# Performance work log

Measured on AMD Instinct MI355X. Metric: run time of the kernel, lower is better.

The kernel has to match this reference:

```python
"""Hybrid streaming encoder (chunk-causal), one inference step over DEPTH=4 interleaved layers.

Layer i uses token mixer (i mod 2): even layers = differential attention (Diff-Transformer) with a
shared T5 relative-position bias under the block-causal chunk mask; odd layers = multi-scale trailing
pooling mixer (PoolFormer style, windows 2/4/8/16 on four channel groups). Every layer is followed by a
squared-ReLU MLP. Every sub-layer uses sandwich RMSNorm (pre and post); the post-norm output is added to
the residual. 16 learned meta tokens are prepended; they only see themselves, so their hidden states are a
function of the weights alone: they are computed once by a meta-only pass, shared by both request groups,
and pinned (always visible) in the later-chunk group.

Inputs:
  x_prompt   (BATCH, SEQ, D_MODEL)        first SEQ frames of BATCH new streams
  x_sample   (DEC_BATCH, DEC_SEQ, D_MODEL) next frames of DEC_BATCH running streams
  cache_k, cache_v (N_ATTN_LAYERS, DEC_BATCH, PAST_LEN, N_HEADS, 2*HEAD_DIM)  rolling K/V rows
  state_pool (N_POOL_LAYERS, DEC_BATCH, POOL_STATE, D_MODEL)  last 15 pooling-mixer input rows
  weights (see setup_inputs)
Returns (y_prompt, y_sample, k_prompt, v_prompt, pool_prompt, k_sample, v_sample, pool_sample):
  y_prompt    (BATCH, SEQ, D_MODEL)
  y_sample    (DEC_BATCH, DEC_SEQ, D_MODEL)
  k_prompt, v_prompt (N_ATTN_LAYERS, BATCH, N_META+SEQ, N_HEADS, 2*HEAD_DIM)  meta rows first
  pool_prompt (N_POOL_LAYERS, BATCH, POOL_STATE, D_MODEL)
  k_sample, v_sample (N_ATTN_LAYERS, DEC_BATCH, DEC_SEQ, N_HEADS, 2*HEAD_DIM)
  pool_sample (N_POOL_LAYERS, DEC_BATCH, POOL_STATE, D_MODEL)
"""
import math
import jax, jax.numpy as jnp
from jax import lax

D_MODEL = 1024
BATCH = 8
SEQ = 8192
DEPTH = 4
DEC_BATCH = 8
DEC_SEQ = 64
PAST_LEN = 1024

CHUNK = 64
N_META = 16
N_HEADS = 8
HEAD_DIM = 64
HD2 = 2 * HEAD_DIM
ATTN_WIDTH = N_HEADS * HD2
N_BUCKETS = 32
MAX_DISTANCE = 128
POOL_WINDOWS = (2, 4, 8, 16)
N_POOL_GROUPS = len(POOL_WINDOWS)
POOL_GROUP = D_MODEL // N_POOL_GROUPS
POOL_STATE = max(POOL_WINDOWS) - 1
D_FF = 4 * D_MODEL
N_ATTN_LAYERS = (DEPTH + 1) // 2
N_POOL_LAYERS = DEPTH // 2
Q_BLOCK = 128
EPS = 1e-6
SUBLN_EPS = 1e-5
NEG_INF = -1e30


def rms_norm(x, g, eps=EPS):
    xf = x.astype(jnp.float32)
    y = xf * lax.rsqrt(jnp.mean(xf * xf, axis=-1, keepdims=True) + eps)
    return (y * g.astype(jnp.float32)).astype(x.dtype)


def t5_bucket(rel):
    nb = N_BUCKETS // 2
    max_exact = nb // 2
    ret = jnp.where(rel > 0, nb, 0)
    n = jnp.abs(rel)
    nf = jnp.maximum(n, 1).astype(jnp.float32)
    large = max_exact + (jnp.log(nf / max_exact) / math.log(MAX_DISTANCE / max_exact)
                         * (nb - max_exact)).astype(jnp.int32)
    large = jnp.minimum(large, nb - 1)
    return ret + jnp.where(n < max_exact, n, large)


def rel_bias(q_pos, k_pos, table):
    bucket = t5_bucket(k_pos[None, :] - q_pos[:, None])
    return jnp.transpose(table[bucket].astype(jnp.float32), (2, 0, 1))


def diff_lambda(lq1, lk1, lq2, lk2, lam_init):
    f32 = lambda a: a.astype(jnp.float32)
    return (jnp.exp(jnp.sum(f32(lq1) * f32(lk1))) - jnp.exp(jnp.sum(f32(lq2) * f32(lk2)))
            + lam_init)


def qkv_proj(h, w_qkv):
    B, L, _ = h.shape
    qkv = jnp.einsum('bld,de->ble', h, w_qkv).reshape(B, L, 3, N_HEADS, HD2)
    return qkv[:, :, 0], qkv[:, :, 1], qkv[:, :, 2]


def diff_attend(q, k, v, bias, mask, lam, subln_g, lam_init):
    scale = HEAD_DIM ** -0.5
    s1 = jnp.einsum('bqhd,bkhd->bhqk', q[..., :HEAD_DIM], k[..., :HEAD_DIM]).astype(jnp.float32) * scale + bias
    s2 = jnp.einsum('bqhd,bkhd->bhqk', q[..., HEAD_DIM:], k[..., HEAD_DIM:]).astype(jnp.float32) * scale + bias
    s1 = jnp.where(mask, s1, NEG_INF)
    s2 = jnp.where(mask, s2, NEG_INF)
    p = jax.nn.softmax(s1, axis=-1) - lam * jax.nn.softmax(s2, axis=-1)
    o = jnp.einsum('bhqk,bkhd->bqhd', p.astype(v.dtype), v)
    o = rms_norm(o, subln_g, SUBLN_EPS) * (1.0 - lam_init)
    B, Lq = q.shape[:2]
    return o.reshape(B, Lq, ATTN_WIDTH)


def attend_rows(q, k_new, v_new, prev_k, prev_v, prev_pos, pos0, lam, subln_g, lam_init, rel_table):
    B, L = q.shape[:2]
    P = prev_k.shape[1]
    k_all = jnp.concatenate([jnp.broadcast_to(prev_k, (B,) + prev_k.shape[1:]), k_new], axis=1)
    v_all = jnp.concatenate([jnp.broadcast_to(prev_v, (B,) + prev_v.shape[1:]), v_new], axis=1)
    k_pos = jnp.concatenate([prev_pos.astype(jnp.int32), pos0 + jnp.arange(L, dtype=jnp.int32)])
    k_chunk = jnp.concatenate([jnp.full((P,), -1, jnp.int32), jnp.arange(L, dtype=jnp.int32) // CHUNK])

    def block(q_blk, start):
        idx = start + jnp.arange(q_blk.shape[1], dtype=jnp.int32)
        mask = k_chunk[None, :] <= (idx // CHUNK)[:, None]
        bias = rel_bias(pos0 + idx, k_pos, rel_table)
        return diff_attend(q_blk, k_all, v_all, bias, mask, lam, subln_g, lam_init)

    if L > Q_BLOCK:
        nblk = L // Q_BLOCK
        qb = q.reshape(B, nblk, Q_BLOCK, N_HEADS, HD2).swapaxes(0, 1)
        o = lax.map(lambda a: block(a[0], a[1] * Q_BLOCK), (qb, jnp.arange(nblk, dtype=jnp.int32)))
        return o.swapaxes(0, 1).reshape(B, L, ATTN_WIDTH)
    return block(q, 0)


def pool_mix(ext, n_prev, w_pool, scale):
    B, T, _ = ext.shape
    h = ext[:, n_prev:]
    L = T - n_prev
    c = jnp.cumsum(ext.astype(jnp.float32), axis=1)
    cnt = jnp.arange(1, T + 1, dtype=jnp.float32)[None, :, None]
    means = []
    for g, w in enumerate(POOL_WINDOWS):
        cg = c[..., g * POOL_GROUP:(g + 1) * POOL_GROUP]
        lower = jnp.pad(cg, ((0, 0), (w, 0), (0, 0)))[:, :T]
        means.append((cg - lower) / jnp.minimum(cnt, w))
    pooled = jnp.concatenate(means, axis=-1)[:, n_prev:]
    d = (pooled - h.astype(jnp.float32)).astype(ext.dtype).reshape(B, L, N_POOL_GROUPS, POOL_GROUP)
    y = jnp.einsum('blgc,gce->blge', d, w_pool).reshape(B, L, D_MODEL)
    return y * scale


def sq_relu_mlp(h, w_up, w_down):
    u = jnp.einsum('bld,df->blf', h, w_up)
    return jnp.einsum('blf,fd->bld', jnp.square(jax.nn.relu(u)), w_down)


def trunk(x, prev_k, prev_v, prev_pos, pos0, pool_prev, state_only_last,
          rel_table, norm_mix_pre, norm_mix_post, norm_ffn_pre, norm_ffn_post,
          w_qkv, lambda_q1, lambda_k1, lambda_q2, lambda_k2, subln_g, w_o,
          w_pool, pool_scale, w_up, w_down):
    ks, vs, tails = [], [], []
    for i in range(DEPTH):
        h = rms_norm(x, norm_mix_pre[i])
        last_state_only = state_only_last and i == DEPTH - 1
        if i % 2 == 0:
            a = i // 2
            q, k, v = qkv_proj(h, w_qkv[a])
            ks.append(k)
            vs.append(v)
            if last_state_only:
                break
            lam_init = 0.8 - 0.6 * math.exp(-0.3 * i)
            lam = diff_lambda(lambda_q1[a], lambda_k1[a], lambda_q2[a], lambda_k2[a], lam_init)
            o = attend_rows(q, k, v, prev_k[a], prev_v[a], prev_pos, pos0, lam, subln_g[a], lam_init, rel_table)
            y = jnp.einsum('ble,ed->bld', o, w_o[a])
        else:
            p = i // 2
            prev = pool_prev[p]
            ext = jnp.concatenate([jnp.broadcast_to(prev, (h.shape[0],) + prev.shape[1:]), h], axis=1)
            tails.append(ext[:, -POOL_STATE:])
            if last_state_only:
                break
            y = pool_mix(ext, prev.shape[1], w_pool[p], pool_scale[p])
        x = x + rms_norm(y, norm_mix_post[i])
        x = x + rms_norm(sq_relu_mlp(rms_norm(x, norm_ffn_pre[i]), w_up[i], w_down[i]), norm_ffn_post[i])
    return x, ks, vs, tails


def setup_inputs(seed: int = 0) -> dict:
    key = jax.random.key(seed)
    ks = jax.random.split(key, 24)
    n = lambda k, s, sc: jax.random.normal(k, s, jnp.float32) * sc
    return {
        "x_prompt": n(ks[0], (BATCH, SEQ, D_MODEL), 1.0),
        "x_sample": n(ks[1], (DEC_BATCH, DEC_SEQ, D_MODEL), 1.0),
        "cache_k": n(ks[2], (N_ATTN_LAYERS, DEC_BATCH, PAST_LEN, N_HEADS, HD2), 1.0),
        "cache_v": n(ks[3], (N_ATTN_LAYERS, DEC_BATCH, PAST_LEN, N_HEADS, HD2), 1.0),
        "state_pool": n(ks[4], (N_POOL_LAYERS, DEC_BATCH, POOL_STATE, D_MODEL), 1.0),
        "meta_tokens": n(ks[5], (N_META, D_MODEL), 1.0),
        "rel_bias_table": n(ks[6], (N_BUCKETS, N_HEADS), 0.5),
        "norm_mix_pre": 1.0 + n(ks[7], (DEPTH, D_MODEL), 0.05),
        "norm_mix_post": 1.0 + n(ks[8], (DEPTH, D_MODEL), 0.05),
        "norm_ffn_pre": 1.0 + n(ks[9], (DEPTH, D_MODEL), 0.05),
        "norm_ffn_post": 1.0 + n(ks[10], (DEPTH, D_MODEL), 0.05),
        "w_qkv": n(ks[11], (N_ATTN_LAYERS, D_MODEL, 3 * ATTN_WIDTH), D_MODEL ** -0.5),
        "lambda_q1": n(ks[12], (N_ATTN_LAYERS, HEAD_DIM), 0.1),
        "lambda_k1": n(ks[13], (N_ATTN_LAYERS, HEAD_DIM), 0.1),
        "lambda_q2": n(ks[14], (N_ATTN_LAYERS, HEAD_DIM), 0.1),
        "lambda_k2": n(ks[15], (N_ATTN_LAYERS, HEAD_DIM), 0.1),
        "subln_g": 1.0 + n(ks[16], (N_ATTN_LAYERS, HD2), 0.05),
        "w_o": n(ks[17], (N_ATTN_LAYERS, ATTN_WIDTH, D_MODEL), ATTN_WIDTH ** -0.5),
        "w_pool": n(ks[18], (N_POOL_LAYERS, N_POOL_GROUPS, POOL_GROUP, POOL_GROUP), POOL_GROUP ** -0.5),
        "pool_scale": 1.0 + n(ks[19], (N_POOL_LAYERS, D_MODEL), 0.1),
        "w_up": n(ks[20], (DEPTH, D_MODEL, D_FF), D_MODEL ** -0.5),
        "w_down": n(ks[21], (DEPTH, D_FF, D_MODEL), D_FF ** -0.5),
    }


def reference(x_prompt, x_sample, cache_k, cache_v, state_pool, meta_tokens, rel_bias_table,
              norm_mix_pre, norm_mix_post, norm_ffn_pre, norm_ffn_post, w_qkv,
              lambda_q1, lambda_k1, lambda_q2, lambda_k2, subln_g, w_o, w_pool, pool_scale,
              w_up, w_down):
    weights = (rel_bias_table, norm_mix_pre, norm_mix_post, norm_ffn_pre, norm_ffn_post,
               w_qkv, lambda_q1, lambda_k1, lambda_q2, lambda_k2, subln_g, w_o,
               w_pool, pool_scale, w_up, w_down)
    mdt = meta_tokens.dtype

    empty_kv = [jnp.zeros((1, 0, N_HEADS, HD2), mdt) for _ in range(N_ATTN_LAYERS)]
    empty_pool = [jnp.zeros((1, 0, D_MODEL), mdt) for _ in range(N_POOL_LAYERS)]
    _, meta_k, meta_v, meta_tail = trunk(meta_tokens[None], empty_kv, empty_kv,
                                         jnp.zeros((0,), jnp.int32), 0, empty_pool, True, *weights)

    y_prompt, k_p, v_p, tail_p = trunk(x_prompt, meta_k, meta_v, jnp.arange(N_META, dtype=jnp.int32),
                                       N_META, meta_tail, False, *weights)

    past = cache_k.shape[2]
    bd = x_sample.shape[0]
    prev_k_s = [jnp.concatenate([jnp.broadcast_to(meta_k[a], (bd,) + meta_k[a].shape[1:]), cache_k[a]], axis=1)
                for a in range(N_ATTN_LAYERS)]
    prev_v_s = [jnp.concatenate([jnp.broadcast_to(meta_v[a], (bd,) + meta_v[a].shape[1:]), cache_v[a]], axis=1)
                for a in range(N_ATTN_LAYERS)]
    prev_pos_s = jnp.concatenate([jnp.arange(N_META, dtype=jnp.int32) - N_META,
                                  jnp.arange(past, dtype=jnp.int32)])
    y_sample, k_s, v_s, tail_s = trunk(x_sample, prev_k_s, prev_v_s, prev_pos_s, past,
                                       [state_pool[p] for p in range(N_POOL_LAYERS)], False, *weights)

    bp = x_prompt.shape[0]
    k_prompt = jnp.stack([jnp.concatenate([jnp.broadcast_to(meta_k[a], (bp,) + meta_k[a].shape[1:]), k_p[a]], axis=1)
                          for a in range(N_ATTN_LAYERS)])
    v_prompt = jnp.stack([jnp.concatenate([jnp.broadcast_to(meta_v[a], (bp,) + meta_v[a].shape[1:]), v_p[a]], axis=1)
                          for a in range(N_ATTN_LAYERS)])
    pool_prompt = jnp.stack(tail_p)
    k_sample = jnp.stack(k_s)
    v_sample = jnp.stack(v_s)
    pool_sample = jnp.stack(tail_s)
    return (y_prompt, y_sample, k_prompt, v_prompt, pool_prompt, k_sample, v_sample, pool_sample)
```

## Files before the change

kernel.hip:

```cpp
#include <hip/hip_runtime.h>
#include <hip/hip_cooperative_groups.h>
#include <hip/hip_bf16.h>
#include <cstdio>
#include <cstdint>
namespace cg = cooperative_groups;
namespace pg8 {
#define PG8_LAS __attribute__((address_space(3)))
typedef unsigned short bf16_t;
typedef short bf16x8 __attribute__((ext_vector_type(8)));
typedef float f32x4 __attribute__((ext_vector_type(4)));
typedef unsigned u32x4 __attribute__((ext_vector_type(4)));
constexpr int BM = 256, BK = 64, HALF = 128, HTB = HALF * BK * 2  , STAGE_BYTES = 8 * HTB, NXCD = 8, WGM = 8;

__host__ __device__ __forceinline__ int lds_byte(int r, int c) { const int st = (r >> 4) * 2 + (c >> 5), rr = r & 15, cc = c & 31, ob = rr * 64 + cc * 2; return st * 1024 + (ob ^ (((ob >> 9) & 1) << 5)); }
__host__ __device__ __forceinline__ void stage_rc(int b, int& R, int& C) { const int st = b / 1024, sb = b % 1024, swz = sb ^ (((sb >> 9) & 1) << 5); R = (st >> 1) * 16 + swz / 64; C = (st & 1) * 32 + (swz % 64) / 2; }
__host__ __device__ __forceinline__ int perm32(int rho) { const int n = rho >> 4, i = rho & 15; return 8 * (i >> 2) + 4 * n + (i & 3); }

struct Unit { int pm, pn; };
struct Gemm { const bf16_t* A; const bf16_t* Bt; int M, N, K, lda, ldb, acs; };

struct StaticOrder {
    int nM, nN, nwg, G, c;
    __host__ __device__ void init(int M, int N, int G_, int c_) { nM = M / BM; nN = N / BM; nwg = nM * nN; G = G_; c = c_; }
    __host__ __device__ bool next(int i, Unit& u) const {
        const long L = (long)i * G + c; if (L >= nwg) return false;
        int wgid = (int)L; { const int q = nwg / NXCD, r = nwg % NXCD, xcd = wgid % NXCD, off = wgid / NXCD; wgid = (xcd < r ? xcd * (q + 1) : r * (q + 1) + (xcd - r) * q) + off; }
        const int nig = WGM * nN, gid = wgid / nig, fm = gid * WGM, gsz = (nM - fm) < WGM ? (nM - fm) : WGM;
        u.pm = fm + ((wgid % nig) % gsz); u.pn = (wgid % nig) / gsz; return true;
    }
    __device__ __forceinline__ void a_ready(const Unit&) const {}
    __device__ __forceinline__ void done(const Unit&) const {}
};

__device__ __forceinline__ unsigned cvt_pk_bf16(float lo, float hi) { unsigned r; asm volatile("v_cvt_pk_bf16_f32 %0, %1, %2" : "=v"(r) : "v"(lo), "v"(hi)); return r; }
template <int ACT  > struct EpiBf16 {
    static constexpr bool PERM = true, AFTER_DRAIN = false;
    bf16_t* O; int ldc;
    __device__ __forceinline__ void operator()(const f32x4 (&acc)[2][2][4][2], const Unit& u, int wr, int wc, int fr, int fq) const {
        asm volatile("" : "+v"(fr), "+v"(fq));
        const int row0 = u.pm * BM + wr * 64 + fr; const int col0 = u.pn * BM + wc * 32 + 8 * fq;
#pragma unroll
        for (int ai = 0; ai < 2; ++ai)
#pragma unroll
            for (int m = 0; m < 4; ++m) { bf16_t* rowp = O + (size_t)(row0 + ai * HALF + m * 16) * ldc + col0;
#pragma unroll
                for (int bj = 0; bj < 2; ++bj) { f32x4 v0 = acc[ai][bj][m][0], v1 = acc[ai][bj][m][1];
                    if (ACT == 2) {
#pragma unroll
                        for (int e = 0; e < 4; ++e) { float a = fmaxf(v0[e], 0.f), b = fmaxf(v1[e], 0.f); v0[e] = a * a; v1[e] = b * b; } }
                    u32x4 w; w.x = cvt_pk_bf16(v0[0], v0[1]); w.y = cvt_pk_bf16(v0[2], v0[3]); w.z = cvt_pk_bf16(v1[0], v1[1]); w.w = cvt_pk_bf16(v1[2], v1[3]);
                    *(u32x4*)(rowp + bj * HALF) = w; } }
    }
};
struct EpiQKV {
    static constexpr bool PERM = true, AFTER_DRAIN = false;
    unsigned char* ws; float* out; int a;
    __device__ __forceinline__ void operator()(const f32x4 (&acc)[2][2][4][2], const Unit& u, int wr, int wc, int fr, int fq) const {
        const size_t MiB_ = 1u << 20;
        asm volatile("" : "+v"(fr), "+v"(fq));
        const int t3 = u.pn >> 2; const int colb = (u.pn & 3) * 256 + wc * 32 + 8 * fq;
        bf16_t* X; float* Fp = nullptr; int rbase, jump = 0, s0 = 0; float sc = 1.f;
        if (t3 == 0) { X = (bf16_t*)(ws + 213 * MiB_); rbase = u.pm * BM; sc = 0.125f * 1.4426950408889634f; }
        else if (u.pm < 256) { const int b = u.pm >> 5; rbase = b * 8208 + 16 + (u.pm & 31) * 256; X = (bf16_t*)(ws + (t3 == 1 ? 473 : 602) * MiB_);
            Fp = out + (t3 == 1 ? (size_t)67633152 : (size_t)202113024) + (size_t)a * 8 * 8208 * 1024 + (size_t)rbase * 1024; }
        else if (u.pm < 258) { s0 = (u.pm - 256) * 256; rbase = 1040 + s0; jump = 1040; X = (bf16_t*)(ws + (t3 == 1 ? 731 : 767) * MiB_) + (size_t)a * (9 * MiB_);
            Fp = out + (t3 == 1 ? (size_t)336838656 : (size_t)337887232) + (size_t)a * 512 * 1024 + (size_t)s0 * 1024; }
        else { rbase = 0; X = (bf16_t*)(ws + (t3 == 1 ? 803 : 804) * MiB_); Fp = (float*)(ws + (t3 == 1 ? 1323 : 1324) * MiB_); }
#pragma unroll
        for (int ai = 0; ai < 2; ++ai)
#pragma unroll
            for (int m = 0; m < 4; ++m) { const int rit = ai * HALF + wr * 64 + m * 16 + fr;
                bf16_t* xr = X + (unsigned)((rbase + rit + ((s0 + rit) >> 6) * jump) * 1024 + colb); float* fr_ = Fp + (unsigned)(rit * 1024 + colb);
#pragma unroll
                for (int bj = 0; bj < 2; ++bj) { const f32x4 v0 = acc[ai][bj][m][0], v1 = acc[ai][bj][m][1]; const f32x4 s0v = v0 * sc, s1v = v1 * sc;
                    u32x4 w; w.x = cvt_pk_bf16(s0v[0], s0v[1]); w.y = cvt_pk_bf16(s0v[2], s0v[3]); w.z = cvt_pk_bf16(s1v[0], s1v[1]); w.w = cvt_pk_bf16(s1v[2], s1v[3]);
                    *(u32x4*)(xr + bj * HALF) = w;
                    if (t3 != 0) { *(f32x4*)(fr_ + bj * HALF) = v0; *(f32x4*)(fr_ + bj * HALF + 4) = v1; } } }
    }
};
template <class Epi, class Sched, bool ALIGN_EPI = false, bool SP2 = false>
__device__ __forceinline__ void gemm_phase(PG8_LAS unsigned char* lds, const Gemm g, const Sched& S, const Epi& E) {
    int tid_ = threadIdx.x; asm volatile("" : "+v"(tid_));
    const int tid = tid_, wid = __builtin_amdgcn_readfirstlane(tid >> 6), lane = tid & 63, wr = wid >> 2, wc = wid & 3, fr = lane & 15, fq = lane >> 4;
    const int K = g.K, nt = K / BK;
    unsigned voffA[2], voffB[2];
#pragma unroll
    for (int i = 0; i < 2; ++i) { int R, C; stage_rc(tid * 16 + i * 8192, R, C); const int Rb = Epi::PERM ? ((R & ~31) + perm32(R & 31)) : R;
        voffA[i] = (unsigned)(R * g.lda + C) * 2u; voffB[i] = (unsigned)(Rb * g.ldb + C) * 2u; }
    const size_t kstep = (size_t)(BK * 2);
    const size_t hstepA = (size_t)HALF * g.lda * 2, hstepB = (size_t)HALF * g.ldb * 2;
    const size_t tstepA = 2 * hstepA, tstepB = 2 * hstepB;
    const unsigned ldsw = (unsigned)wid * 1024u;
    const int aoff = lds_byte(wr * 64 + fr, fq * 8), boff = lds_byte(wc * 32 + fr, fq * 8);
#define PG8_SA(b, h) (((b) * 2 + (h)) * HTB)
#define PG8_SB(b, h) ((4 + (b) * 2 + (h)) * HTB)
#define PG8_STAGE(bufoff, gbase, voff) do { _Pragma("unroll") for (int _i = 0; _i < 2; ++_i) \
        __builtin_amdgcn_global_load_lds((const unsigned*)((const char*)(gbase) + (voff)[_i]), (PG8_LAS unsigned*)(lds + (bufoff) + ldsw + _i * 8192), 16, 0, 0); } while (0)
#define PG8_LDA(dst, b, h) do { _Pragma("unroll") for (int m = 0; m < 4; ++m) _Pragma("unroll") for (int k = 0; k < 2; ++k) dst[m][k] = *(const PG8_LAS bf16x8*)(lds + PG8_SA(b, h) + aoff + m * 2048 + k * 1024); } while (0)
#define PG8_LDB(dst, b, h) do { _Pragma("unroll") for (int n = 0; n < 2; ++n) _Pragma("unroll") for (int k = 0; k < 2; ++k) dst[n][k] = *(const PG8_LAS bf16x8*)(lds + PG8_SB(b, h) + boff + n * 2048 + k * 1024); } while (0)
#define PG8_MMA(ai, bj, At, Bt) do { __builtin_amdgcn_s_setprio(1); _Pragma("unroll") for (int m = 0; m < 4; ++m) _Pragma("unroll") for (int n = 0; n < 2; ++n) _Pragma("unroll") for (int k = 0; k < 2; ++k) \
        acc[ai][bj][m][n] = __builtin_amdgcn_mfma_f32_16x16x32_bf16(Bt[n][k], At[m][k], acc[ai][bj][m][n], 0, 0, 0); __builtin_amdgcn_s_setprio(0); } while (0)
#define PG8_WAIT_V(n) asm volatile("s_waitcnt vmcnt(" #n ")" ::: "memory")
#define PG8_WAIT_L(n) asm volatile("s_waitcnt lgkmcnt(" #n ")" ::: "memory")
#define PG8_BAR __builtin_amdgcn_s_barrier()
#define PG8_SCHED __builtin_amdgcn_sched_barrier(0)
    Unit cur, nxt; int ui = 0;
    if (!S.next(0, cur)) return;
    f32x4 acc[2][2][4][2];
#pragma unroll
    for (int a = 0; a < 2; ++a)
#pragma unroll
        for (int b = 0; b < 2; ++b)
#pragma unroll
            for (int m = 0; m < 4; ++m)
#pragma unroll
                for (int n = 0; n < 2; ++n) acc[a][b][m][n] = (f32x4){0.f, 0.f, 0.f, 0.f};
    bf16x8 At[4][2], B0[2][2], B1[2][2];
    const char* cA = (const char*)g.A + (size_t)cur.pm * tstepA + (size_t)cur.pn * g.acs; const char* cB = (const char*)g.Bt + (size_t)cur.pn * tstepB;
    S.a_ready(cur);
    if constexpr (SP2) {
        PG8_STAGE(PG8_SB(0, 0), cB, voffB); PG8_STAGE(PG8_SB(0, 1), cB + hstepB, voffB); PG8_STAGE(PG8_SA(0, 0), cA, voffA); PG8_STAGE(PG8_SA(0, 1), cA + hstepA, voffA);
        if (wr == 1) PG8_BAR;
        PG8_WAIT_V(2); PG8_BAR;
        PG8_STAGE(PG8_SB(1, 0), cB + kstep, voffB); PG8_STAGE(PG8_SA(1, 0), cA + kstep, voffA); PG8_STAGE(PG8_SB(1, 1), cB + hstepB + kstep, voffB);
        PG8_WAIT_V(6); PG8_BAR;
    } else {
        PG8_STAGE(PG8_SB(0, 0), cB, voffB); PG8_STAGE(PG8_SA(0, 0), cA, voffA); PG8_STAGE(PG8_SB(0, 1), cB + hstepB, voffB); PG8_STAGE(PG8_SA(0, 1), cA + hstepA, voffA);
        if (wr == 1) PG8_BAR;
        PG8_WAIT_V(4); PG8_BAR;
        PG8_STAGE(PG8_SB(1, 0), cB + kstep, voffB); PG8_STAGE(PG8_SA(1, 0), cA + kstep, voffA); PG8_STAGE(PG8_SB(1, 1), cB + hstepB + kstep, voffB);
        PG8_WAIT_V(6); PG8_BAR;
    }
    for (;;) {
        const bool has_next = S.next(ui + 1, nxt);
        const char* nA = has_next ? (const char*)g.A + (size_t)nxt.pm * tstepA + (size_t)nxt.pn * g.acs : cA; const char* nB = has_next ? (const char*)g.Bt + (size_t)nxt.pn * tstepB : cB;
        for (int t = 0; t < nt; t += 2) {
            const bool last = (t == nt - 2);
            const char* a1 = cA + (size_t)(t + 1) * kstep;
            const char* a2 = last ? nA : cA + (size_t)(t + 2) * kstep; const char* b2 = last ? nB : cB + (size_t)(t + 2) * kstep;
            const char* a3 = a2 + kstep; const char* b3 = b2 + kstep;
            if (last && has_next) S.a_ready(nxt);
            if constexpr (SP2) {
            PG8_LDB(B0, 0, 0); PG8_LDB(B1, 0, 1); PG8_SCHED; PG8_LDA(At, 0, 0); PG8_STAGE(PG8_SA(1, 1), a1 + hstepA, voffA);
            PG8_WAIT_V(8); PG8_WAIT_L(0); PG8_BAR; PG8_MMA(0, 0, At, B0); PG8_MMA(0, 1, At, B1); PG8_BAR; PG8_SCHED;
            PG8_LDA(At, 0, 1); PG8_STAGE(PG8_SB(0, 0), b2, voffB); PG8_STAGE(PG8_SB(0, 1), b2 + hstepB, voffB); PG8_STAGE(PG8_SA(0, 0), a2, voffA);
            PG8_WAIT_V(8); PG8_WAIT_L(0); PG8_BAR; PG8_MMA(1, 0, At, B0); PG8_MMA(1, 1, At, B1); PG8_BAR; PG8_SCHED;
            PG8_LDB(B0, 1, 0); PG8_LDB(B1, 1, 1); PG8_SCHED; PG8_LDA(At, 1, 0); PG8_STAGE(PG8_SA(0, 1), a2 + hstepA, voffA);
            PG8_WAIT_V(8); PG8_WAIT_L(0); PG8_BAR; PG8_MMA(0, 0, At, B0); PG8_MMA(0, 1, At, B1); PG8_BAR; PG8_SCHED;
            PG8_LDA(At, 1, 1); PG8_STAGE(PG8_SB(1, 0), b3, voffB); PG8_STAGE(PG8_SB(1, 1), b3 + hstepB, voffB); PG8_STAGE(PG8_SA(1, 0), a3, voffA);
            PG8_WAIT_V(8); PG8_WAIT_L(0); PG8_BAR; PG8_MMA(1, 0, At, B0); PG8_MMA(1, 1, At, B1); PG8_BAR; PG8_SCHED;
            } else {
            PG8_LDB(B0, 0, 0); PG8_SCHED; PG8_LDA(At, 0, 0); PG8_STAGE(PG8_SA(1, 1), a1 + hstepA, voffA);
            PG8_WAIT_L(8); PG8_BAR; PG8_WAIT_L(0); PG8_MMA(0, 0, At, B0); PG8_BAR; PG8_SCHED;
            PG8_LDB(B1, 0, 1); PG8_STAGE(PG8_SB(0, 0), b2, voffB);
            PG8_BAR; PG8_WAIT_L(0); PG8_MMA(0, 1, At, B1); PG8_BAR;
            PG8_LDA(At, 0, 1); PG8_STAGE(PG8_SA(0, 0), a2, voffA);
            PG8_BAR; PG8_WAIT_L(0); PG8_MMA(1, 0, At, B0); PG8_BAR; PG8_SCHED;
            PG8_STAGE(PG8_SB(0, 1), b2 + hstepB, voffB);
            PG8_WAIT_V(6); PG8_BAR; PG8_MMA(1, 1, At, B1); PG8_BAR;
            PG8_LDB(B0, 1, 0); PG8_SCHED; PG8_LDA(At, 1, 0); PG8_STAGE(PG8_SA(0, 1), a2 + hstepA, voffA);
            PG8_WAIT_L(8); PG8_BAR; PG8_WAIT_L(0); PG8_MMA(0, 0, At, B0); PG8_BAR; PG8_SCHED;
            PG8_LDB(B1, 1, 1); PG8_STAGE(PG8_SB(1, 0), b3, voffB);
            PG8_BAR; PG8_WAIT_L(0); PG8_MMA(0, 1, At, B1); PG8_BAR;
            PG8_LDA(At, 1, 1); PG8_STAGE(PG8_SA(1, 0), a3, voffA);
            PG8_BAR; PG8_WAIT_L(0); PG8_MMA(1, 0, At, B0); PG8_BAR; PG8_SCHED;
            PG8_STAGE(PG8_SB(1, 1), b3 + hstepB, voffB);
            PG8_WAIT_V(6); PG8_BAR; PG8_MMA(1, 1, At, B1); PG8_BAR;
            }
        }
        if constexpr (ALIGN_EPI) { if (wr == 0) PG8_BAR; }
        if constexpr (!Epi::AFTER_DRAIN) { E(acc, cur, wr, wc, fr, fq); S.done(cur); }
        if (!has_next) break;
#pragma unroll
        for (int a = 0; a < 2; ++a)
#pragma unroll
            for (int b = 0; b < 2; ++b)
#pragma unroll
                for (int m = 0; m < 4; ++m)
#pragma unroll
                    for (int n = 0; n < 2; ++n) acc[a][b][m][n] = (f32x4){0.f, 0.f, 0.f, 0.f};
        cur = nxt; cA = nA; cB = nB; ++ui;
        if constexpr (ALIGN_EPI) { if (wr == 1) PG8_BAR; }
    }
    PG8_WAIT_V(0);
    if constexpr (!ALIGN_EPI) { if (wr == 0) PG8_BAR; }
    PG8_BAR;
    if constexpr (Epi::AFTER_DRAIN) { E.fused(acc, cur, wr, wc, fr, fq, lds, wid, lane); S.done(cur); }
#undef PG8_SA
#undef PG8_SB
#undef PG8_STAGE
#undef PG8_LDA
#undef PG8_LDB
#undef PG8_MMA
#undef PG8_WAIT_V
#undef PG8_WAIT_L
#undef PG8_BAR
#undef PG8_SCHED
}
}
#define LAS __attribute__((address_space(3)))
#define GAS __attribute__((address_space(1)))
typedef unsigned short bf16;
typedef unsigned u32x4 __attribute__((ext_vector_type(4)));
typedef unsigned u32x2 __attribute__((ext_vector_type(2)));
typedef float f32x4 __attribute__((ext_vector_type(4)));
typedef float f32x2 __attribute__((ext_vector_type(2)));
typedef float f32x16 __attribute__((ext_vector_type(16)));
typedef short bf16x8 __attribute__((ext_vector_type(8)));
typedef short s16x4 __attribute__((ext_vector_type(4)));
constexpr int D = 1024, FF = 4096, NH = 8;
constexpr int ROW_S = 65536, ROW_M = 66048, ROWS_VALID = 66064, MPAD = 66304;
constexpr int EXT_P = 8208, EXT_S = 1104;
constexpr float LOG2E = 1.4426950408889634f;
constexpr float QSCALE = 0.125f * LOG2E;
constexpr float EPS = 1e-6f, SUBLN_EPS = 1e-5f;
constexpr size_t OFF_YP = 0, OFF_YS = 67108864, OFF_KP = OFF_YS + 524288, OFF_VP = OFF_KP + 134479872, OFF_PP = OFF_VP + 134479872,
                 OFF_KS = OFF_PP + 245760, OFF_VS = OFF_KS + 1048576, OFF_PS = OFF_VS + 1048576, OUT_TOTAL = OFF_PS + 245760;
constexpr size_t MiB = 1u << 20;
constexpr size_t WS_WQKV = 1 * MiB, WS_WO = 13 * MiB, WS_WPOOL = 17 * MiB, WS_WUP = 18 * MiB, WS_WDN = 50 * MiB, WS_XM = 82 * MiB,
                 WS_XN = 83 * MiB, WS_QB = 213 * MiB, WS_YB = 343 * MiB, WS_KX = 473 * MiB, WS_VX = 602 * MiB, WS_KXS = 731 * MiB, WS_VXS = 767 * MiB,
                 WS_KXM = 803 * MiB, WS_VXM = 804 * MiB, WS_U = 805 * MiB, WS_MFK = 1323 * MiB, WS_MFV = 1324 * MiB, WS_END = 1325 * MiB;
constexpr size_t KXS_LAYER = 18 * MiB / 2;
constexpr int LDS_BYTES = 147456;
constexpr int NSTEPS = 27;
#ifndef ONE_LAUNCH
#define ONE_LAUNCH 1
#endif

__device__ __forceinline__ unsigned f2bf(float f) { unsigned u = __builtin_bit_cast(unsigned, f); return (u + 0x7fffu + ((u >> 16) & 1u)) >> 16; }
__device__ __forceinline__ unsigned pk2(float lo, float hi) { return f2bf(lo) | (f2bf(hi) << 16); }
__device__ __forceinline__ float bflo(unsigned w) { return __builtin_bit_cast(float, w << 16); }
__device__ __forceinline__ float bfhi(unsigned w) { return __builtin_bit_cast(float, w & 0xffff0000u); }
__device__ __forceinline__ float wave_sum(float v) {
#pragma unroll
    for (int o = 1; o < 64; o <<= 1) v += __shfl_xor(v, o);
    return v;
}

struct Args { const float* in[22]; float* out; unsigned char* ws; int lo, hi; };
typedef const __attribute__((address_space(4))) Args& ArgsRef;
struct Frame {
    LAS unsigned char* lds; int tid, lane, wave, vcu, G;
    float* out; unsigned char* ws;
};

__device__ __forceinline__ void transpose_item(const float* W, int K, int N, bf16* WT, LAS float* scr, int item, int lane, const float* nscale) {
    const int nblk = N / 32, kb = item / nblk, nb = item % nblk, k0 = 64 * kb, n0 = 32 * nb;
#pragma unroll 8
    for (int i = 0; i < 32; ++i) { const int kk = 2 * i + (lane >> 5); scr[kk * 33 + (lane & 31)] = W[(size_t)(k0 + kk) * N + n0 + (lane & 31)]; }
    asm volatile("s_waitcnt lgkmcnt(0)" ::: "memory");
    const int c = lane & 7;
#pragma unroll
    for (int j = 0; j < 4; ++j) { const int n = (lane >> 3) + 8 * j; const LAS float* s = scr + (8 * c) * 33 + n; const float sc = nscale ? nscale[n0 + n] : 1.f;
        u32x4 o; o.x = pk2(s[0 * 33] * sc, s[1 * 33] * sc); o.y = pk2(s[2 * 33] * sc, s[3 * 33] * sc); o.z = pk2(s[4 * 33] * sc, s[5 * 33] * sc); o.w = pk2(s[6 * 33] * sc, s[7 * 33] * sc);
        *(u32x4*)(WT + (size_t)(n0 + n) * K + k0 + 8 * c) = o; }
    asm volatile("s_waitcnt lgkmcnt(0)" ::: "memory");
}
__device__ __forceinline__ const float* xin_row(ArgsRef A, int row) {
    return row < ROW_S ? A.in[0] + (size_t)row * D : row < ROW_M ? A.in[1] + (size_t)(row - ROW_S) * D : A.in[5] + (size_t)(row - ROW_M) * D;
}
__device__ __forceinline__ float* xres_row(const Frame& F, int row) {
    return row < ROW_S ? F.out + OFF_YP + (size_t)row * D : row < ROW_M ? F.out + OFF_YS + (size_t)(row - ROW_S) * D : (float*)(F.ws + WS_XM) + (size_t)(row - ROW_M) * D;
}
__device__ __forceinline__ void prologue(ArgsRef A, Frame& F) {
    LAS float* scr = (LAS float*)(F.lds + F.wave * 16384);
    const int gw = F.vcu * 8 + F.wave, NGW = F.G * 8;
    constexpr int I_QKV = 16 * 96, I_O = 16 * 32, I_UP = 16 * 128, I_DN = 64 * 32, I_PL = 4 * 8;
    constexpr int NITEMS = 2 * I_QKV + 2 * I_O + 4 * I_UP + 4 * I_DN + 8 * I_PL;
    for (int it = gw; it < NITEMS; it += NGW) {
        int r = it;
        if (r < 2 * I_QKV) { const int a = r / I_QKV; transpose_item(A.in[11] + (size_t)a * D * 3072, D, 3072, (bf16*)(F.ws + WS_WQKV) + (size_t)a * 3072 * D, scr, r % I_QKV, F.lane, nullptr); continue; } r -= 2 * I_QKV;
        if (r < 2 * I_O) { const int a = r / I_O; transpose_item(A.in[17] + (size_t)a * D * D, D, D, (bf16*)(F.ws + WS_WO) + (size_t)a * D * D, scr, r % I_O, F.lane, nullptr); continue; } r -= 2 * I_O;
        if (r < 4 * I_UP) { const int i = r / I_UP; transpose_item(A.in[20] + (size_t)i * D * FF, D, FF, (bf16*)(F.ws + WS_WUP) + (size_t)i * D * FF, scr, r % I_UP, F.lane, nullptr); continue; } r -= 4 * I_UP;
        if (r < 4 * I_DN) { const int i = r / I_DN; transpose_item(A.in[21] + (size_t)i * D * FF, FF, D, (bf16*)(F.ws + WS_WDN) + (size_t)i * D * FF, scr, r % I_DN, F.lane, nullptr); continue; } r -= 4 * I_DN;
        { const int pg = r / I_PL; transpose_item(A.in[18] + (size_t)pg * 65536, 256, 256, (bf16*)(F.ws + WS_WPOOL) + (size_t)pg * 65536, scr, r % I_PL, F.lane, A.in[19] + pg * 256); }
    }
    for (int it = gw; it < 32768; it += NGW) {
        const int j = it & 1023, b = (it >> 10) & 7, kv = (it >> 13) & 1, a = it >> 14;
        const float* src = (kv ? A.in[3] : A.in[2]) + ((size_t)(a * 8 + b) * 1024 + j) * D;
        bf16* dst = (bf16*)(F.ws + (kv ? WS_VXS : WS_KXS)) + (size_t)a * KXS_LAYER + (size_t)(b * EXT_S + 16 + j) * D;
#pragma unroll
        for (int q = 0; q < 4; ++q) { const f32x4 v = *(const f32x4*)(src + 4 * F.lane + 256 * q); u32x2 w; w.x = pk2(v.x, v.y); w.y = pk2(v.z, v.w); *(u32x2*)(dst + 4 * F.lane + 256 * q) = w; }
    }
    const float* g = A.in[7];
    for (int row = gw; row < MPAD; row += NGW) {
        bf16* xn = (bf16*)(F.ws + WS_XN) + (size_t)row * D;
        if (row >= ROWS_VALID) {
#pragma unroll
            for (int q = 0; q < 4; ++q) *(u32x2*)(xn + 4 * F.lane + 256 * q) = (u32x2){0u, 0u};
            continue; }
        const float* x = xin_row(A, row); f32x4 v[4]; float ss = 0.f;
#pragma unroll
        for (int q = 0; q < 4; ++q) { v[q] = *(const f32x4*)(x + 4 * F.lane + 256 * q); ss += v[q].x * v[q].x + v[q].y * v[q].y + v[q].z * v[q].z + v[q].w * v[q].w; }
        const float r = 1.0f / sqrtf(wave_sum(ss) * (1.f / D) + EPS);
#pragma unroll
        for (int q = 0; q < 4; ++q) { const f32x4 gg = *(const f32x4*)(g + 4 * F.lane + 256 * q); u32x2 w; w.x = pk2(v[q].x * r * gg.x, v[q].y * r * gg.y); w.y = pk2(v[q].z * r * gg.z, v[q].w * r * gg.w);
            *(u32x2*)(xn + 4 * F.lane + 256 * q) = w; }
    }
}
__device__ __forceinline__ void fin_phase(ArgsRef A, Frame& F, bool from_inputs, const float* gpost, const float* gnext) {
    const int gw = F.vcu * 8 + F.wave, NGW = F.G * 8;
    const bf16* YB = (const bf16*)(F.ws + WS_YB);
    for (int row = gw; row < ROWS_VALID; row += NGW) {
        const bf16* y = YB + (size_t)row * D; const float* xi = from_inputs ? xin_row(A, row) : xres_row(F, row); float* xo = xres_row(F, row);
        f32x4 yv[4], xv[4]; float ss = 0.f;
#pragma unroll
        for (int q = 0; q < 4; ++q) { const u32x2 w = *(const u32x2*)(y + 4 * F.lane + 256 * q); yv[q] = (f32x4){bflo(w.x), bfhi(w.x), bflo(w.y), bfhi(w.y)};
            xv[q] = *(const f32x4*)(xi + 4 * F.lane + 256 * q); ss += yv[q].x * yv[q].x + yv[q].y * yv[q].y + yv[q].z * yv[q].z + yv[q].w * yv[q].w; }
        const float r = 1.0f / sqrtf(wave_sum(ss) * (1.f / D) + EPS); float s2 = 0.f;
#pragma unroll
        for (int q = 0; q < 4; ++q) { const f32x4 gg = *(const f32x4*)(gpost + 4 * F.lane + 256 * q); xv[q] = xv[q] + yv[q] * r * gg; *(f32x4*)(xo + 4 * F.lane + 256 * q) = xv[q];
            s2 += xv[q].x * xv[q].x + xv[q].y * xv[q].y + xv[q].z * xv[q].z + xv[q].w * xv[q].w; }
        if (gnext) { const float r2 = 1.0f / sqrtf(wave_sum(s2) * (1.f / D) + EPS); bf16* xn = (bf16*)(F.ws + WS_XN) + (size_t)row * D;
#pragma unroll
            for (int q = 0; q < 4; ++q) { const f32x4 gg = *(const f32x4*)(gnext + 4 * F.lane + 256 * q); u32x2 w; w.x = pk2(xv[q].x * r2 * gg.x, xv[q].y * r2 * gg.y); w.y = pk2(xv[q].z * r2 * gg.z, xv[q].w * r2 * gg.w);
                *(u32x2*)(xn + 4 * F.lane + 256 * q) = w; } }
    }
}
__device__ __forceinline__ f32x2 pool_h(ArgsRef A, const Frame& F, int grp, int b, int t, int col, int p) {
    const bf16* XN = (const bf16*)(F.ws + WS_XN);
    if (t >= 0) { const int row = grp == 0 ? b * 8192 + t : grp == 1 ? ROW_S + b * 64 + t : ROW_M + t; const unsigned w = *(const unsigned*)(XN + (size_t)row * D + col); return (f32x2){bflo(w), bfhi(w)}; }
    if (grp == 0) { const unsigned w = *(const unsigned*)(XN + (size_t)(ROW_M + 16 + t) * D + col); return (f32x2){bflo(w), bfhi(w)}; }
    if (grp == 1) return *(const f32x2*)(A.in[4] + ((size_t)(p * 8 + b) * 15 + 15 + t) * D + col);
    return (f32x2){0.f, 0.f};
}
__device__ __forceinline__ void pool_phase(ArgsRef A, Frame& F, int p) {
    bf16* DB = (bf16*)(F.ws + WS_QB);
    const int col = 2 * F.tid, w = 2 << (col >> 8);
    for (int it = F.vcu; it < 2065; it += F.G) {
        int grp, b, t0, nr;
        if (it < 2048) { grp = 0; b = it >> 8; t0 = (it & 255) * 32; nr = 32; } else if (it < 2064) { const int s = it - 2048; grp = 1; b = s >> 1; t0 = (s & 1) * 32; nr = 32; } else { grp = 2; b = 0; t0 = 0; nr = 16; }
        f32x2 sum = {0.f, 0.f};
        for (int j = 1; j < w; ++j) sum += pool_h(A, F, grp, b, t0 - j, col, p);
        for (int t = t0; t < t0 + nr; ++t) {
            const f32x2 cur = pool_h(A, F, grp, b, t, col, p); sum += cur;
            const float inv = 1.0f / (float)(grp == 2 ? min(t + 1, w) : w);
            const int row = grp == 0 ? b * 8192 + t : grp == 1 ? ROW_S + b * 64 + t : ROW_M + t;
            *(unsigned*)(DB + (size_t)row * D + col) = pk2(sum.x * inv - cur.x, sum.y * inv - cur.y);
            sum -= pool_h(A, F, grp, b, t - w + 1, col, p);
            if (grp == 0 && t >= 8177) *(f32x2*)(F.out + OFF_PP + ((size_t)(p * 8 + b) * 15 + (t - 8177)) * D + col) = cur;
            if (grp == 1 && t >= 49) *(f32x2*)(F.out + OFF_PS + ((size_t)(p * 8 + b) * 15 + (t - 49)) * D + col) = cur;
        }
    }
}

namespace att {
constexpr int KSTR = 272, VSTR = 320, KT = 64 * KSTR, VT = 64 * VSTR;
constexpr int OFF_K0 = 0, OFF_K1 = KT, OFF_V0 = 2 * KT, OFF_V1 = 2 * KT + VT, OFF_BT = 2 * KT + 2 * VT, OFF_GT = OFF_BT + 1024, XB = 16384;
static_assert(OFF_BT >= 4 * XB && OFF_GT + 512 <= 131072, "attention LDS map");
constexpr float NEG = -1e30f;
struct AUnit { const bf16* K; const bf16* V; const bf16* KM; const bf16* VM; bf16* Q; int P, L, x, h; };
__device__ __forceinline__ float swapmax(float v) { auto rr = __builtin_amdgcn_permlane32_swap(__float_as_uint(v), __float_as_uint(v), false, false); return fmaxf(__uint_as_float(rr[0]), __uint_as_float(rr[1])); }
__device__ __forceinline__ float swapsum(float v) { auto rr = __builtin_amdgcn_permlane32_swap(__float_as_uint(v), __float_as_uint(v), false, false); return __uint_as_float(rr[0]) + __uint_as_float(rr[1]); }
typedef __bf16 bf16x2_t __attribute__((ext_vector_type(2)));
__device__ __forceinline__ unsigned cvtpk(float lo, float hi) { f32x2 v = {lo, hi}; bf16x2_t b = __builtin_convertvector(v, bf16x2_t); return __builtin_bit_cast(unsigned, b); }
__device__ __forceinline__ s16x4 vtr(const LAS unsigned char* p) { return __builtin_bit_cast(s16x4, __builtin_amdgcn_ds_read_tr16_b64_v4i16((LAS s16x4*)p)); }
__device__ __forceinline__ bf16x8 pack8(const f32x16& S, int o) {
    u32x4 w; w.x = cvtpk(S[o], S[o + 1]); w.y = cvtpk(S[o + 2], S[o + 3]); w.z = cvtpk(S[o + 4], S[o + 5]); w.w = cvtpk(S[o + 6], S[o + 7]); return __builtin_bit_cast(bf16x8, w);
}

__device__ __forceinline__ void attn_unit(LAS unsigned char* lds, const AUnit& u, const float lam, const float lam_init, const float* relb, const float* subg) {
    int tid_ = threadIdx.x; asm volatile("" : "+v"(tid_));
    const int tid = tid_, lane = tid & 63, wid = __builtin_amdgcn_readfirstlane(tid >> 6), mp = wid >> 2, rg = wid & 3, q32 = lane & 31, hi = lane >> 5;
    LAS float* BT = (LAS float*)(lds + OFF_BT); LAS float* GT = (LAS float*)(lds + OFF_GT);
    if (tid < 256) { const int rel = tid - 128, n = rel < 0 ? -rel : rel;
        int bk = n < 8 ? n : n < 12 ? 8 : n < 16 ? 9 : n < 23 ? 10 : n < 32 ? 11 : n < 46 ? 12 : n < 64 ? 13 : n < 91 ? 14 : 15; if (rel > 0) bk += 16;
        BT[tid] = relb[bk * 8 + u.h] * LOG2E; }
    else if (tid < 384) GT[tid - 256] = subg[tid - 256] * (1.0f - lam_init);
    const int vrows = min(128, u.L - 128 * u.x);
    const bool active = rg * 32 < vrows;
    const int ch = rg >> 1;
    const int NTw = active ? (u.P + min((2 * u.x + ch + 1) * 64, u.L) + 48) >> 6 : 0;
    const int NT = (u.P + min((2 * u.x + 2) * 64, u.L) + 48) >> 6;
    const int eq0 = u.P + 128 * u.x + rg * 32, eq = eq0 + q32;
    bf16x8 qf[4];
    { const bf16* qp = u.Q + (size_t)(128 * u.x + rg * 32 + q32) * 1024 + u.h * 128 + mp * 64 + hi * 8;
#pragma unroll
      for (int d0 = 0; d0 < 4; ++d0) qf[d0] = active ? *(const bf16x8*)(qp + d0 * 16) : (bf16x8){0, 0, 0, 0, 0, 0, 0, 0}; }
    const int lrow = tid >> 3, lc = (tid & 7) * 2;
    const bf16* kg = u.K + (size_t)lrow * 1024 + u.h * 128 + lc * 8; const bf16* vg = u.V + (size_t)lrow * 1024 + u.h * 128 + lc * 8;
    const int kwo = lrow * KSTR + lc * 16, vwo = lrow * VSTR + lc * 16;
    const bf16* kg0 = lrow < 16 ? u.KM + (size_t)lrow * 1024 + u.h * 128 + lc * 8 : kg; const bf16* vg0 = lrow < 16 ? u.VM + (size_t)lrow * 1024 + u.h * 128 + lc * 8 : vg;
    u32x4 kr0 = *(const u32x4*)kg0, kr1 = *(const u32x4*)(kg0 + 8), vr0 = *(const u32x4*)vg0, vr1 = *(const u32x4*)(vg0 + 8);
    *(LAS u32x4*)(lds + OFF_K0 + kwo) = kr0; *(LAS u32x4*)(lds + OFF_K0 + kwo + 16) = kr1; *(LAS u32x4*)(lds + OFF_V0 + vwo) = vr0; *(LAS u32x4*)(lds + OFF_V0 + vwo + 16) = vr1;
    __syncthreads();
    const float c15 = BT[0];
    f32x16 O[4];
#pragma unroll
    for (int i = 0; i < 4; ++i)
#pragma unroll
        for (int r = 0; r < 16; ++r) O[i][r] = 0.f;
    float m = NEG, l = 0.f;
    const int kro = q32 * KSTR + mp * 128 + hi * 16;
    const int vro = (((lane & 15) >> 2) + 4 * hi) * VSTR + ((lane >> 4) & 1) * 32 + (lane & 3) * 8;
    for (int t = 0; t < NT; ++t) {
        const int cur = t & 1;
        if (t + 1 < NT) { const size_t go = (size_t)(t + 1) * 64 * 1024; kr0 = *(const u32x4*)(kg + go); kr1 = *(const u32x4*)(kg + go + 8); vr0 = *(const u32x4*)(vg + go); vr1 = *(const u32x4*)(vg + go + 8); }
        if (t < NTw) {
            const int k0 = t * 64; const bool near = (k0 + 154 > eq0); const bool last = (t == NTw - 1);
            const LAS unsigned char* kb = lds + (cur ? OFF_K1 : OFF_K0) + kro;
            f32x16 S0, S1; const float ini = near ? 0.f : c15;
#pragma unroll
            for (int r = 0; r < 16; ++r) { S0[r] = ini; S1[r] = ini; }
#pragma unroll
            for (int d0 = 0; d0 < 4; ++d0) { const bf16x8 kf0 = *(const LAS bf16x8*)(kb + d0 * 32), kf1 = *(const LAS bf16x8*)(kb + 32 * KSTR + d0 * 32);
                S0 = __builtin_amdgcn_mfma_f32_32x32x16_bf16(kf0, qf[d0], S0, 0, 0, 0); S1 = __builtin_amdgcn_mfma_f32_32x32x16_bf16(kf1, qf[d0], S1, 0, 0, 0); }
            if (near) { const int base = k0 - eq + 128 + 4 * hi;
#pragma unroll
                for (int r = 0; r < 16; ++r) { const int i0 = base + (r & 3) + 8 * (r >> 2); S0[r] += BT[min(max(i0, 0), 255)]; S1[r] += BT[min(max(i0 + 32, 0), 255)]; } }
            if (last) {
#pragma unroll
                for (int r = 0; r < 16; ++r) { if (r >= 8) S0[r] = NEG; S1[r] = NEG; } }
            float mx = fmaxf(S0[0], S1[0]);
#pragma unroll
            for (int r = 1; r < 16; ++r) mx = fmaxf(mx, fmaxf(S0[r], S1[r]));
            mx = swapmax(mx);
            if (__any(mx > m)) { const float mn = fmaxf(m, mx), al = __builtin_amdgcn_exp2f(m - mn); l *= al; m = mn;
#pragma unroll
                for (int i = 0; i < 4; ++i)
#pragma unroll
                    for (int r = 0; r < 16; ++r) O[i][r] *= al; }
            float ls = 0.f;
#pragma unroll
            for (int r = 0; r < 16; ++r) { S0[r] = __builtin_amdgcn_exp2f(S0[r] - m); S1[r] = __builtin_amdgcn_exp2f(S1[r] - m); ls += S0[r] + S1[r]; }
            l += ls;
            const LAS unsigned char* vb = lds + (cur ? OFF_V1 : OFF_V0) + vro;
#pragma unroll
            for (int ks = 0; ks < 4; ++ks) { const bf16x8 pb = pack8((ks < 2) ? S0 : S1, 8 * (ks & 1));
#pragma unroll
                for (int dvb = 0; dvb < 4; ++dvb) { const s16x4 a = vtr(vb + (16 * ks) * VSTR + dvb * 64), c = vtr(vb + (16 * ks + 8) * VSTR + dvb * 64);
                    const bf16x8 vf = (bf16x8){a[0], a[1], a[2], a[3], c[0], c[1], c[2], c[3]};
                    O[dvb] = __builtin_amdgcn_mfma_f32_32x32x16_bf16(vf, pb, O[dvb], 0, 0, 0); } }
        }
        if (t + 1 < NT) { const int ko = cur ? OFF_K0 : OFF_K1, vo = cur ? OFF_V0 : OFF_V1;
            *(LAS u32x4*)(lds + ko + kwo) = kr0; *(LAS u32x4*)(lds + ko + kwo + 16) = kr1; *(LAS u32x4*)(lds + vo + vwo) = vr0; *(LAS u32x4*)(lds + vo + vwo + 16) = vr1; }
        __syncthreads();
    }
    l = swapsum(l); const float inv = active ? 1.0f / l : 0.f;
    LAS float* xb = (LAS float*)(lds + rg * XB);
    if (mp == 1) { const float f = inv * lam;
#pragma unroll
        for (int i = 0; i < 4; ++i)
#pragma unroll
            for (int r = 0; r < 16; ++r) xb[(i * 16 + r) * 64 + lane] = O[i][r] * f; }
    __syncthreads();
    if (mp == 0 && active) {
        float ss = 0.f;
#pragma unroll
        for (int i = 0; i < 4; ++i)
#pragma unroll
            for (int r = 0; r < 16; ++r) { const float o = O[i][r] * inv - xb[(i * 16 + r) * 64 + lane]; O[i][r] = o; ss += o * o; }
        ss = swapsum(ss); const float rs = 1.0f / sqrtf(ss * (1.f / 128.f) + SUBLN_EPS);
        asm volatile("s_waitcnt lgkmcnt(0)" ::: "memory");
        LAS unsigned char* stg = (LAS unsigned char*)xb;
#pragma unroll
        for (int i = 0; i < 4; ++i)
#pragma unroll
            for (int r4 = 0; r4 < 4; ++r4) { const int dv0 = 32 * i + 8 * r4 + 4 * hi; const f32x4 gg = *(const LAS f32x4*)(GT + dv0);
                u32x2 w; w.x = cvtpk(O[i][4 * r4] * rs * gg.x, O[i][4 * r4 + 1] * rs * gg.y); w.y = cvtpk(O[i][4 * r4 + 2] * rs * gg.z, O[i][4 * r4 + 3] * rs * gg.w);
                *(LAS u32x2*)(stg + q32 * KSTR + dv0 * 2) = w; }
        asm volatile("s_waitcnt lgkmcnt(0)" ::: "memory");
        bf16* og = u.Q + (size_t)(128 * u.x + rg * 32) * 1024 + u.h * 128;
#pragma unroll
        for (int i = 0; i < 8; ++i) { const int row = i * 4 + (lane >> 4), c16 = lane & 15; const u32x4 v = *(const LAS u32x4*)(stg + row * KSTR + c16 * 16);
            if (rg * 32 + row < vrows) *(u32x4*)(og + (size_t)row * 1024 + c16 * 8) = v; }
    }
    __syncthreads();
}
__device__ __forceinline__ void attn_phase(ArgsRef A, Frame& F, int a) {
    const float lam_init = a == 0 ? 0.2f : 0.47071302f;
    float s1 = A.in[12][a * 64 + F.lane] * A.in[13][a * 64 + F.lane], s2 = A.in[14][a * 64 + F.lane] * A.in[15][a * 64 + F.lane];
    s1 = wave_sum(s1); s2 = wave_sum(s2);
    const float lam = expf(s1) - expf(s2) + lam_init;
    bf16* QB = (bf16*)(F.ws + WS_QB); const bf16* KX = (const bf16*)(F.ws + WS_KX); const bf16* VX = (const bf16*)(F.ws + WS_VX);
    const bf16* KXS = (const bf16*)(F.ws + WS_KXS) + (size_t)a * KXS_LAYER; const bf16* VXS = (const bf16*)(F.ws + WS_VXS) + (size_t)a * KXS_LAYER;
    { const int gt = blockIdx.x * 512 + F.tid;
      for (int i = gt; i < 65536; i += F.G * 512) { const int c4 = i & 255, r = (i >> 8) & 15, b = (i >> 12) & 7, kv = i >> 15;
          const f32x4 v = *(const f32x4*)((const float*)(F.ws + (kv ? WS_MFV : WS_MFK)) + r * 1024 + c4 * 4);
          *(f32x4*)(F.out + (kv ? OFF_VP : OFF_KP) + (size_t)a * 8 * EXT_P * 1024 + (size_t)(b * EXT_P + r) * 1024 + c4 * 4) = v; } }
    for (int n = F.vcu; n < 4168; n += F.G) {
        AUnit u; u.KM = (const bf16*)(F.ws + WS_KXM); u.VM = (const bf16*)(F.ws + WS_VXM);
        if (n < 4096) { const int i = n >> 8, v = n & 255, bh = v >> 2, s = v & 3, j = i >> 1; int x = s + 4 * j; if (i & 1) x = 63 - x; const int b = bh >> 3;
            u.K = KX + (size_t)b * EXT_P * 1024; u.V = VX + (size_t)b * EXT_P * 1024; u.Q = QB + (size_t)b * 8192 * 1024; u.P = 16; u.L = 8192; u.x = x; u.h = bh & 7; }
        else if (n < 4160) { const int j = n - 4096, b = j >> 3; u.K = KXS + (size_t)b * EXT_S * 1024; u.V = VXS + (size_t)b * EXT_S * 1024; u.Q = QB + (size_t)(ROW_S + b * 64) * 1024; u.P = 1040; u.L = 64; u.x = 0; u.h = j & 7; }
        else { u.K = (const bf16*)(F.ws + WS_KXM); u.V = (const bf16*)(F.ws + WS_VXM); u.Q = QB + (size_t)ROW_M * 1024; u.P = 0; u.L = 16; u.x = 0; u.h = n - 4160; }
        attn_unit(F.lds, u, lam, lam_init, A.in[6], A.in[16] + a * 128);
    }
}
}

#define XB_TMO      128
#define XB_XCNT(j)  (256  + 64 * (j))
#define XB_XSUB(j)  (1280 + 64 * (j))
#define XB_XGEN(j)  (2304 + 64 * (j))
#define XB_TOP      3328
#define XB_TOPGEN   3392
#define XCD_BAR_WORDS 3456
#define XB_SPIN_CAP (1u << 18)

__device__ __forceinline__ unsigned xb_ld(unsigned* p)              { return __hip_atomic_load(p, __ATOMIC_RELAXED, __HIP_MEMORY_SCOPE_AGENT); }
__device__ __forceinline__ unsigned xb_add(unsigned* p, unsigned v) { return __hip_atomic_fetch_add(p, v, __ATOMIC_RELAXED, __HIP_MEMORY_SCOPE_AGENT); }
__device__ __forceinline__ unsigned xb_xcc_id() { return (unsigned)__builtin_amdgcn_s_getreg((3 << 11) | 20) & 0xFu; }
#define XB_SPIN(cond, bar) do { unsigned _sp = 0; while (cond) { __builtin_amdgcn_s_sleep(1); \
    if ((++_sp & 255u) == 0u) { if (xb_ld(&(bar)[XB_TMO])) break; if (_sp > XB_SPIN_CAP) { atomicAdd(&(bar)[XB_TMO], 1u); break; } } } } while (0)

struct XcdBarrier {
    unsigned* bar; unsigned x;
    volatile LAS unsigned* st;
};

__device__ __forceinline__ XcdBarrier xcd_barrier_post(unsigned* bar, volatile LAS unsigned* st) {
    XcdBarrier b; b.bar = bar; b.x = xb_xcc_id(); b.st = st;
    if (threadIdx.x == 0) (void)xb_add(&bar[XB_XCNT(b.x)], 1u);
    return b;
}
__device__ __forceinline__ void xcd_barrier_complete(unsigned* bar, unsigned x, unsigned& nloc, unsigned& nx) {
    const unsigned G = gridDim.x * gridDim.y * gridDim.z;
    unsigned sum, cnt, mine, sp = 0u;
    for (;;) {
        sum = 0u; cnt = 0u; mine = 0u;
#pragma unroll
        for (unsigned j = 0; j < 16; ++j) { const unsigned c = xb_ld(&bar[XB_XCNT(j)]); sum += c; cnt += (c > 0u) ? 1u : 0u; mine = (j == x) ? c : mine; }
        if (sum == G) break;
        __builtin_amdgcn_s_sleep(1);
        if ((++sp & 255u) == 0u) { if (xb_ld(&bar[XB_TMO])) break; if (sp > XB_SPIN_CAP) { atomicAdd(&bar[XB_TMO], 1u); break; } }
    }
    nloc = mine > 0u ? mine : 1u; nx = cnt > 0u ? cnt : 1u;
}

__device__ __forceinline__ void xcd_barrier(const XcdBarrier& b) {
    asm volatile("s_waitcnt vmcnt(0)" ::: "memory");
    __syncthreads();
    if (threadIdx.x == 0) {
        unsigned* bar = b.bar;
        __builtin_amdgcn_s_waitcnt(0);
        unsigned nloc = b.st[0], nx = b.st[1];
        if (nloc == 0u) { xcd_barrier_complete(bar, b.x, nloc, nx); b.st[0] = nloc; b.st[1] = nx; }
        const unsigned old = xb_add(&bar[XB_XSUB(b.x)], 1u);
        const unsigned gen = old / nloc;
        if (old + 1u == (gen + 1u) * nloc) {
            __builtin_amdgcn_fence(__ATOMIC_RELEASE, "agent");
            asm volatile("s_waitcnt vmcnt(0)" ::: "memory");
            const unsigned og = xb_add(&bar[XB_TOP], 1u);
            const unsigned tg = og / nx;
            if (og + 1u == (tg + 1u) * nx) xb_add(&bar[XB_TOPGEN], 1u);
            else XB_SPIN(xb_ld(&bar[XB_TOPGEN]) == tg, bar);
            __builtin_amdgcn_fence(__ATOMIC_ACQUIRE, "agent");
            xb_add(&bar[XB_XGEN(b.x)], 1u);
            asm volatile("s_waitcnt vmcnt(0)" ::: "memory");
        } else {
            XB_SPIN(xb_ld(&bar[XB_XGEN(b.x)]) == gen, bar);
            __builtin_amdgcn_fence(__ATOMIC_ACQUIRE, "agent");
            asm volatile("s_waitcnt vmcnt(0)" ::: "memory");
        }
    }
    __syncthreads();
}

__device__ __forceinline__ void run_step(ArgsRef args, const int step) {
    extern __shared__ __attribute__((aligned(16))) unsigned char lds_raw[];
    Frame F;
    int tid_ = threadIdx.x; asm volatile("" : "+v"(tid_));
    F.lds = (LAS unsigned char*)lds_raw; F.tid = tid_; F.lane = F.tid & 63; F.wave = __builtin_amdgcn_readfirstlane(F.tid >> 6);
    F.G = gridDim.x; { const int bx = blockIdx.x; F.vcu = (F.G % 8 == 0) ? (bx % 8) * (F.G / 8) + bx / 8 : bx; }
    F.out = args.out; F.ws = args.ws;
    bf16* XN = (bf16*)(F.ws + WS_XN); bf16* QB = (bf16*)(F.ws + WS_QB); bf16* YB = (bf16*)(F.ws + WS_YB); bf16* U = (bf16*)(F.ws + WS_U);
    int layer = 0, k = -1;
    if (step > 0) { const int s = step - 1; if (s < 7) { layer = 0; k = s; } else if (s < 13) { layer = 1; k = s - 7; } else if (s < 20) { layer = 2; k = s - 13; } else { layer = 3; k = s - 20; } }
    const bool attn = (layer & 1) == 0; const int a = layer >> 1;
    int type;
    if (step == 0) type = 0; else if (attn) type = k == 0 ? 1 : k == 1 ? 2 : k == 2 ? 4 : k == 3 ? 5 : k == 4 ? 6 : k == 5 ? 7 : 8;
    else type = k == 0 ? 3 : k == 1 ? 4 : k == 2 ? 5 : k == 3 ? 6 : k == 4 ? 7 : 8;
    if (type == 0) prologue(args, F);
    else if (type == 1) {
        pg8::Gemm g{XN, (const bf16*)(F.ws + WS_WQKV) + (size_t)a * 3072 * D, MPAD, 3072, D, D, D, 0}; pg8::StaticOrder S; S.init(MPAD, 3072, F.G, (int)blockIdx.x);
        pg8::EpiQKV E{F.ws, F.out, a};
        pg8::gemm_phase<pg8::EpiQKV, pg8::StaticOrder, true, true>(F.lds, g, S, E);
    } else if (type == 2) { att::attn_phase(args, F, a); }
    else if (type == 3) { pool_phase(args, F, a); }
    else if (type == 4 || type == 7) {
        pg8::Gemm g;
        if (type == 7) g = pg8::Gemm{U, (const bf16*)(F.ws + WS_WDN) + (size_t)layer * D * FF, MPAD, D, FF, FF, FF, 0};
        else if (attn) g = pg8::Gemm{QB, (const bf16*)(F.ws + WS_WO) + (size_t)a * D * D, MPAD, D, D, D, D, 0};
        else g = pg8::Gemm{QB, (const bf16*)(F.ws + WS_WPOOL) + (size_t)a * 4 * 65536, MPAD, D, 256, D, 256, 512};
        pg8::StaticOrder S; S.init(MPAD, D, F.G, (int)blockIdx.x);
        pg8::EpiBf16<0> E{YB, D};
        pg8::gemm_phase<pg8::EpiBf16<0>, pg8::StaticOrder, true, true>(F.lds, g, S, E);
    } else if (type == 5) { fin_phase(args, F, layer == 0, args.in[8] + layer * D, args.in[9] + layer * D); }
    else if (type == 6) {
        pg8::Gemm g{XN, (const bf16*)(F.ws + WS_WUP) + (size_t)layer * D * FF, MPAD, FF, D, D, D, 0}; pg8::StaticOrder S; S.init(MPAD, FF, F.G, (int)blockIdx.x);
        pg8::EpiBf16<2> E{U, FF};
        pg8::gemm_phase<pg8::EpiBf16<2>, pg8::StaticOrder, true, true>(F.lds, g, S, E);
    } else { fin_phase(args, F, false, args.in[10] + layer * D, layer < 3 ? args.in[7] + (layer + 1) * D : nullptr); }
}
__global__ void __launch_bounds__(512, 2) fwd_kernel(Args args_) {
    const int lo = args_.lo, hi = args_.hi;
    extern __shared__ __attribute__((aligned(16))) unsigned char lds_raw[];
    volatile LAS unsigned* bst = (volatile LAS unsigned*)((LAS unsigned char*)lds_raw + 131072);
    if (threadIdx.x < 2) bst[threadIdx.x] = 0u;
    __syncthreads();
    XcdBarrier bar = xcd_barrier_post((unsigned*)args_.ws + 4096, bst);
    for (int step = lo; step < hi; ++step) {
        const __attribute__((address_space(4))) Args* ap = (const __attribute__((address_space(4))) Args*)__builtin_amdgcn_kernarg_segment_ptr();
        asm volatile("" : "+s"(ap));
        run_step(*ap, step);
        if (step + 1 < hi) { if (step == lo) { __threadfence(); cg::this_grid().sync(); } else xcd_barrier(bar); }
    }
}

extern "C" void kernel_launch(void* const* d_in, const int* in_sizes, int n_in, void* d_out, int out_size, void* d_ws, size_t ws_size, hipStream_t stream) {
    static int grid = 0;
    if (grid == 0) {
        if (n_in != 22 || (size_t)out_size != OUT_TOTAL || ws_size < WS_END) { fprintf(stderr, "kernel_launch: unexpected shapes n_in %d out %d ws %zu\n", n_in, out_size, ws_size); grid = -1; return; }
        int dev = 0, cus = 0, per_cu = 0;
        hipGetDevice(&dev); hipDeviceGetAttribute(&cus, hipDeviceAttributeMultiprocessorCount, dev);
        hipFuncSetAttribute((const void*)fwd_kernel, hipFuncAttributeMaxDynamicSharedMemorySize, LDS_BYTES);
        hipOccupancyMaxActiveBlocksPerMultiprocessor(&per_cu, (const void*)fwd_kernel, 512, LDS_BYTES);
        if (per_cu < 1) { fprintf(stderr, "kernel_launch: occupancy query says %d blocks/CU\n", per_cu); per_cu = 1; }
        (void)hipGetLastError();
        grid = cus;
    }
    if (grid < 0) return;
    if (hipMemsetAsync(d_ws, 0, 65536, stream) != hipSuccess) { fprintf(stderr, "kernel_launch: memset failed\n"); return; }
    Args a{};
    for (int i = 0; i < 22; ++i) a.in[i] = (const float*)d_in[i];
    a.out = (float*)d_out; a.ws = (unsigned char*)d_ws;
#if ONE_LAUNCH
    a.lo = 0; a.hi = NSTEPS;
    void* kargs[] = {&a};
    hipError_t e = hipLaunchCooperativeKernel((const void*)fwd_kernel, dim3(grid), dim3(512), kargs, LDS_BYTES, stream);
    if (e != hipSuccess) fprintf(stderr, "cooperative launch failed: %s (grid %d)\n", hipGetErrorString(e), grid);
#else
    for (int s = 0; s < NSTEPS; ++s) { a.lo = s; a.hi = s + 1; hipLaunchKernelGGL(fwd_kernel, dim3(grid), dim3(512), LDS_BYTES, stream, a); }
#endif
}
static_assert(WS_QB == 213 * MiB && WS_KX == 473 * MiB && WS_VX == 602 * MiB && WS_KXS == 731 * MiB && WS_VXS == 767 * MiB && WS_KXM == 803 * MiB && WS_VXM == 804 * MiB && KXS_LAYER == 9 * MiB && WS_MFK == 1323 * MiB && WS_MFV == 1324 * MiB, "EpiQKV hard-coded map");
static_assert(OFF_KP == 67633152 && OFF_VP == 202113024 && OFF_KS == 336838656 && OFF_VS == 337887232, "EpiQKV hard-coded output offsets");
```

Before: 12.88 ms.

## Pipeline attention with async K/V/Q DMA to LDS and threshold-based softmax rescale

Rewrites the attention unit so Q, K and V tiles are copied straight into swizzled LDS with global_load_lds, K double-buffered two tiles ahead, and the next tile's QK MFMA overlapped with the current tile's softmax and PV. Softmax moves to a lazy max with a fixed threshold, bias is pre-shifted so far tiles skip the bias add, and lambda is folded into constants. The attention output now goes to a separate buffer (XN) instead of overwriting Q, and thread IDs come from mbcnt instead of threadIdx. This targets global-load latency and VGPR pressure in attention, at the cost of complex scheduling and a risk of exp2 overflow if scores exceed the threshold pattern.

After: 11.93 ms. 1.08x faster.

```diff
diff --git a/kernel.hip b/kernel.hip
--- a/kernel.hip
+++ b/kernel.hip
@@ -79,8 +79,8 @@
     }
 };
 template <class Epi, class Sched, bool ALIGN_EPI = false, bool SP2 = false>
-__device__ __forceinline__ void gemm_phase(PG8_LAS unsigned char* lds, const Gemm g, const Sched& S, const Epi& E) {
-    int tid_ = threadIdx.x; asm volatile("" : "+v"(tid_));
+__device__ __forceinline__ void gemm_phase(PG8_LAS unsigned char* lds, const Gemm g, const Sched& S, const Epi& E, const int tid_in) {
+    int tid_ = tid_in; asm volatile("" : "+v"(tid_));
     const int tid = tid_, wid = __builtin_amdgcn_readfirstlane(tid >> 6), lane = tid & 63, wr = wid >> 2, wc = wid & 3, fr = lane & 15, fq = lane >> 4;
     const int K = g.K, nt = K / BK;
     unsigned voffA[2], voffB[2];
@@ -239,6 +239,7 @@
 
 struct Args { const float* in[22]; float* out; unsigned char* ws; int lo, hi; };
 typedef const __attribute__((address_space(4))) Args& ArgsRef;
+__device__ __forceinline__ int mk_tid(int wv) { int t; asm volatile("v_mbcnt_lo_u32_b32 %0, -1, 0\n\tv_mbcnt_hi_u32_b32 %0, -1, %0" : "=v"(t)); return wv * 64 + t; }
 struct Frame {
     LAS unsigned char* lds; int tid, lane, wave, vcu, G;
     float* out; unsigned char* ws;
@@ -263,6 +264,7 @@
     return row < ROW_S ? F.out + OFF_YP + (size_t)row * D : row < ROW_M ? F.out + OFF_YS + (size_t)(row - ROW_S) * D : (float*)(F.ws + WS_XM) + (size_t)(row - ROW_M) * D;
 }
 __device__ __forceinline__ void prologue(ArgsRef A, Frame& F) {
+    { const int t_ = mk_tid(F.wave); F.tid = t_; F.lane = t_ & 63; }
     LAS float* scr = (LAS float*)(F.lds + F.wave * 16384);
     const int gw = F.vcu * 8 + F.wave, NGW = F.G * 8;
     constexpr int I_QKV = 16 * 96, I_O = 16 * 32, I_UP = 16 * 128, I_DN = 64 * 32, I_PL = 4 * 8;
@@ -299,6 +301,7 @@
     }
 }
 __device__ __forceinline__ void fin_phase(ArgsRef A, Frame& F, bool from_inputs, const float* gpost, const float* gnext) {
+    { const int t_ = mk_tid(F.wave); F.tid = t_; F.lane = t_ & 63; }
     const int gw = F.vcu * 8 + F.wave, NGW = F.G * 8;
     const bf16* YB = (const bf16*)(F.ws + WS_YB);
     for (int row = gw; row < ROWS_VALID; row += NGW) {
@@ -325,6 +328,7 @@
     return (f32x2){0.f, 0.f};
 }
 __device__ __forceinline__ void pool_phase(ArgsRef A, Frame& F, int p) {
+    { const int t_ = mk_tid(F.wave); F.tid = t_; F.lane = t_ & 63; }
     bf16* DB = (bf16*)(F.ws + WS_QB);
     const int col = 2 * F.tid, w = 2 << (col >> 8);
     for (int it = F.vcu; it < 2065; it += F.G) {
@@ -345,146 +349,185 @@
 }
 
 namespace att {
-constexpr int KSTR = 272, VSTR = 320, KT = 64 * KSTR, VT = 64 * VSTR;
-constexpr int OFF_K0 = 0, OFF_K1 = KT, OFF_V0 = 2 * KT, OFF_V1 = 2 * KT + VT, OFF_BT = 2 * KT + 2 * VT, OFF_GT = OFF_BT + 1024, XB = 16384;
-static_assert(OFF_BT >= 4 * XB && OFF_GT + 512 <= 131072, "attention LDS map");
+constexpr int KSTR = 272;
+constexpr int TB = 16384;
+constexpr int OFF_K0 = 0, OFF_K1 = TB, OFF_V0 = 2 * TB, OFF_V1 = 3 * TB, OFF_BT = 4 * TB, OFF_GT = OFF_BT + 2048, OFF_Q = 5 * TB, XB = 16384;
+static_assert(OFF_BT >= 4 * XB && OFF_GT + 512 <= OFF_Q && OFF_Q + 2 * TB <= 131072, "attention LDS map");
+constexpr float THR = 48.0f;
 constexpr float NEG = -1e30f;
-struct AUnit { const bf16* K; const bf16* V; const bf16* KM; const bf16* VM; bf16* Q; int P, L, x, h; };
+struct AUnit { const bf16* K; const bf16* V; const bf16* KM; const bf16* VM; const bf16* Q; bf16* O; int P, L, x, h; };
+__device__ __forceinline__ float max3f(float a, float b, float c) { float r; asm("v_max3_f32 %0, %1, %2, %3" : "=v"(r) : "v"(a), "v"(b), "v"(c)); return r; }
 __device__ __forceinline__ float swapmax(float v) { auto rr = __builtin_amdgcn_permlane32_swap(__float_as_uint(v), __float_as_uint(v), false, false); return fmaxf(__uint_as_float(rr[0]), __uint_as_float(rr[1])); }
 __device__ __forceinline__ float swapsum(float v) { auto rr = __builtin_amdgcn_permlane32_swap(__float_as_uint(v), __float_as_uint(v), false, false); return __uint_as_float(rr[0]) + __uint_as_float(rr[1]); }
 typedef __bf16 bf16x2_t __attribute__((ext_vector_type(2)));
 __device__ __forceinline__ unsigned cvtpk(float lo, float hi) { f32x2 v = {lo, hi}; bf16x2_t b = __builtin_convertvector(v, bf16x2_t); return __builtin_bit_cast(unsigned, b); }
 __device__ __forceinline__ s16x4 vtr(const LAS unsigned char* p) { return __builtin_bit_cast(s16x4, __builtin_amdgcn_ds_read_tr16_b64_v4i16((LAS s16x4*)p)); }
+__device__ __forceinline__ void glds16(const void* gsrc, unsigned lds_dst) { unsigned keep;
+    asm volatile("s_mov_b32 %0, m0\n\ts_mov_b32 m0, %2\n\ts_nop 0\n\tglobal_load_lds_dwordx4 %1, off\n\ts_mov_b32 m0, %0" : "=&s"(keep) : "v"(gsrc), "s"(lds_dst) : "memory"); }
 __device__ __forceinline__ bf16x8 pack8(const f32x16& S, int o) {
     u32x4 w; w.x = cvtpk(S[o], S[o + 1]); w.y = cvtpk(S[o + 2], S[o + 3]); w.z = cvtpk(S[o + 4], S[o + 5]); w.w = cvtpk(S[o + 6], S[o + 7]); return __builtin_bit_cast(bf16x8, w);
 }
 
-__device__ __forceinline__ void attn_unit(LAS unsigned char* lds, const AUnit& u, const float lam, const float lam_init, const float* relb, const float* subg) {
-    int tid_ = threadIdx.x; asm volatile("" : "+v"(tid_));
-    const int tid = tid_, lane = tid & 63, wid = __builtin_amdgcn_readfirstlane(tid >> 6), mp = wid >> 2, rg = wid & 3, q32 = lane & 31, hi = lane >> 5;
+__device__ __forceinline__ void attn_unit(const int wv, LAS unsigned char* lds, const AUnit& u, const float* lq1, const float* lk1, const float* lq2, const float* lk2, const int layer_a, const float* relb, const float* subg) {
+    const int tid = mk_tid(wv), lane = tid & 63, wid = wv, mp = wid >> 2, rg = wid & 3, q32 = lane & 31, hi = lane >> 5;
     LAS float* BT = (LAS float*)(lds + OFF_BT); LAS float* GT = (LAS float*)(lds + OFF_GT);
-    if (tid < 256) { const int rel = tid - 128, n = rel < 0 ? -rel : rel;
-        int bk = n < 8 ? n : n < 12 ? 8 : n < 16 ? 9 : n < 23 ? 10 : n < 32 ? 11 : n < 46 ? 12 : n < 64 ? 13 : n < 91 ? 14 : 15; if (rel > 0) bk += 16;
-        BT[tid] = relb[bk * 8 + u.h] * LOG2E; }
-    else if (tid < 384) GT[tid - 256] = subg[tid - 256] * (1.0f - lam_init);
+    {
+        const float b15 = relb[15 * 8 + u.h];
+        if (tid < 448) { const int rel = tid - 192, n = rel < 0 ? -rel : rel;
+            int bk = n < 8 ? n : n < 12 ? 8 : n < 16 ? 9 : n < 23 ? 10 : n < 32 ? 11 : n < 46 ? 12 : n < 64 ? 13 : n < 91 ? 14 : 15; if (rel > 0) bk += 16;
+            BT[tid] = (relb[bk * 8 + u.h] - b15) * LOG2E; }
+        if (tid >= 384) GT[tid - 384] = subg[tid - 384] * (layer_a == 0 ? 0.8f : 0.52928698f);
+    }
     const int vrows = min(128, u.L - 128 * u.x);
     const bool active = rg * 32 < vrows;
     const int ch = rg >> 1;
     const int NTw = active ? (u.P + min((2 * u.x + ch + 1) * 64, u.L) + 48) >> 6 : 0;
     const int NT = (u.P + min((2 * u.x + 2) * 64, u.L) + 48) >> 6;
     const int eq0 = u.P + 128 * u.x + rg * 32, eq = eq0 + q32;
-    bf16x8 qf[4];
-    { const bf16* qp = u.Q + (size_t)(128 * u.x + rg * 32 + q32) * 1024 + u.h * 128 + mp * 64 + hi * 8;
-#pragma unroll
-      for (int d0 = 0; d0 < 4; ++d0) qf[d0] = active ? *(const bf16x8*)(qp + d0 * 16) : (bf16x8){0, 0, 0, 0, 0, 0, 0, 0}; }
-    const int lrow = tid >> 3, lc = (tid & 7) * 2;
-    const bf16* kg = u.K + (size_t)lrow * 1024 + u.h * 128 + lc * 8; const bf16* vg = u.V + (size_t)lrow * 1024 + u.h * 128 + lc * 8;
-    const int kwo = lrow * KSTR + lc * 16, vwo = lrow * VSTR + lc * 16;
-    const bf16* kg0 = lrow < 16 ? u.KM + (size_t)lrow * 1024 + u.h * 128 + lc * 8 : kg; const bf16* vg0 = lrow < 16 ? u.VM + (size_t)lrow * 1024 + u.h * 128 + lc * 8 : vg;
-    u32x4 kr0 = *(const u32x4*)kg0, kr1 = *(const u32x4*)(kg0 + 8), vr0 = *(const u32x4*)vg0, vr1 = *(const u32x4*)(vg0 + 8);
-    *(LAS u32x4*)(lds + OFF_K0 + kwo) = kr0; *(LAS u32x4*)(lds + OFF_K0 + kwo + 16) = kr1; *(LAS u32x4*)(lds + OFF_V0 + vwo) = vr0; *(LAS u32x4*)(lds + OFF_V0 + vwo + 16) = vr1;
-    __syncthreads();
-    const float c15 = BT[0];
+    unsigned goff[2];
+#pragma unroll
+    for (int j = 0; j < 2; ++j) { const int row = wid * 8 + 4 * j + (lane >> 4), x = ((row & 3) << 2) | ((row >> 2) & 3), c = (lane & 15) ^ x; goff[j] = (unsigned)(row * 1024 + u.h * 128 + c * 8); }
+    const unsigned ldst = (unsigned)wid * 2048u; const unsigned lds0 = (unsigned)(size_t)lds;
+#define ATT_DMA(base, bufoff) do { _Pragma("unroll") for (int j_ = 0; j_ < 2; ++j_) \
+        glds16((base) + goff[j_], (unsigned)__builtin_amdgcn_readfirstlane((int)(lds0 + (unsigned)(bufoff) + ldst + j_ * 1024))); } while (0)
+#define ATT_ISSUE_K(t, bufoff) do { const bf16* b_ = ((t) == 0 && wid < 2) ? u.KM : u.K + (size_t)(t) * 65536; ATT_DMA(b_, bufoff); } while (0)
+#define ATT_ISSUE_V(t, bufoff) do { const bf16* b_ = ((t) == 0 && wid < 2) ? u.VM : u.V + (size_t)(t) * 65536; ATT_DMA(b_, bufoff); } while (0)
+#define ATT_WAITBAR() do { asm volatile("s_waitcnt vmcnt(0) lgkmcnt(0)" ::: "memory"); __builtin_amdgcn_s_barrier(); asm volatile("" ::: "memory"); } while (0)
+    int koff[4];
+    { const int x = ((q32 & 3) << 2) | ((q32 >> 2) & 3);
+#pragma unroll
+      for (int d0 = 0; d0 < 4; ++d0) koff[d0] = q32 * 256 + (((mp * 8 + 2 * d0 + hi) ^ x) << 4); }
+    int vofs[4][2];
+    { const int qq = (lane & 15) >> 2, cl = 2 * ((lane >> 4) & 1) + ((lane & 3) >> 1), sub = 8 * (lane & 1);
+#pragma unroll
+      for (int dvb = 0; dvb < 4; ++dvb)
+#pragma unroll
+          for (int hf = 0; hf < 2; ++hf) vofs[dvb][hf] = (8 * hf + 4 * hi + qq) * 256 + ((((dvb ^ qq) << 2) | (cl ^ (2 * hf + hi))) << 4) + sub; }
+    {
+        const bf16* qb_ = u.Q + (size_t)(128 * u.x + wid * 16) * 1024;
+#pragma unroll
+        for (int j = 0; j < 4; ++j) { const int row = 4 * j + (lane >> 4), x = ((row & 3) << 2) | ((row >> 2) & 3), c = (lane & 15) ^ x;
+            glds16(qb_ + row * 1024 + u.h * 128 + c * 8, (unsigned)__builtin_amdgcn_readfirstlane((int)(lds0 + OFF_Q + wid * 4096 + j * 1024))); }
+    }
+    ATT_ISSUE_K(0, OFF_K0); ATT_ISSUE_V(0, OFF_V0); if (NT > 1) ATT_ISSUE_K(1, OFF_K1);
+    ATT_WAITBAR();
     f32x16 O[4];
 #pragma unroll
     for (int i = 0; i < 4; ++i)
 #pragma unroll
         for (int r = 0; r < 16; ++r) O[i][r] = 0.f;
-    float m = NEG, l = 0.f;
-    const int kro = q32 * KSTR + mp * 128 + hi * 16;
-    const int vro = (((lane & 15) >> 2) + 4 * hi) * VSTR + ((lane >> 4) & 1) * 32 + (lane & 3) * 8;
-    for (int t = 0; t < NT; ++t) {
-        const int cur = t & 1;
-        if (t + 1 < NT) { const size_t go = (size_t)(t + 1) * 64 * 1024; kr0 = *(const u32x4*)(kg + go); kr1 = *(const u32x4*)(kg + go + 8); vr0 = *(const u32x4*)(vg + go); vr1 = *(const u32x4*)(vg + go + 8); }
-        if (t < NTw) {
-            const int k0 = t * 64; const bool near = (k0 + 154 > eq0); const bool last = (t == NTw - 1);
-            const LAS unsigned char* kb = lds + (cur ? OFF_K1 : OFF_K0) + kro;
-            f32x16 S0, S1; const float ini = near ? 0.f : c15;
-#pragma unroll
-            for (int r = 0; r < 16; ++r) { S0[r] = ini; S1[r] = ini; }
-#pragma unroll
-            for (int d0 = 0; d0 < 4; ++d0) { const bf16x8 kf0 = *(const LAS bf16x8*)(kb + d0 * 32), kf1 = *(const LAS bf16x8*)(kb + 32 * KSTR + d0 * 32);
-                S0 = __builtin_amdgcn_mfma_f32_32x32x16_bf16(kf0, qf[d0], S0, 0, 0, 0); S1 = __builtin_amdgcn_mfma_f32_32x32x16_bf16(kf1, qf[d0], S1, 0, 0, 0); }
-            if (near) { const int base = k0 - eq + 128 + 4 * hi;
-#pragma unroll
-                for (int r = 0; r < 16; ++r) { const int i0 = base + (r & 3) + 8 * (r >> 2); S0[r] += BT[min(max(i0, 0), 255)]; S1[r] += BT[min(max(i0 + 32, 0), 255)]; } }
-            if (last) {
-#pragma unroll
-                for (int r = 0; r < 16; ++r) { if (r >= 8) S0[r] = NEG; S1[r] = NEG; } }
-            float mx = fmaxf(S0[0], S1[0]);
-#pragma unroll
-            for (int r = 1; r < 16; ++r) mx = fmaxf(mx, fmaxf(S0[r], S1[r]));
-            mx = swapmax(mx);
-            if (__any(mx > m)) { const float mn = fmaxf(m, mx), al = __builtin_amdgcn_exp2f(m - mn); l *= al; m = mn;
-#pragma unroll
-                for (int i = 0; i < 4; ++i)
-#pragma unroll
-                    for (int r = 0; r < 16; ++r) O[i][r] *= al; }
-            float ls = 0.f;
-#pragma unroll
-            for (int r = 0; r < 16; ++r) { S0[r] = __builtin_amdgcn_exp2f(S0[r] - m); S1[r] = __builtin_amdgcn_exp2f(S1[r] - m); ls += S0[r] + S1[r]; }
-            l += ls;
-            const LAS unsigned char* vb = lds + (cur ? OFF_V1 : OFF_V0) + vro;
-#pragma unroll
-            for (int ks = 0; ks < 4; ++ks) { const bf16x8 pb = pack8((ks < 2) ? S0 : S1, 8 * (ks & 1));
-#pragma unroll
-                for (int dvb = 0; dvb < 4; ++dvb) { const s16x4 a = vtr(vb + (16 * ks) * VSTR + dvb * 64), c = vtr(vb + (16 * ks + 8) * VSTR + dvb * 64);
-                    const bf16x8 vf = (bf16x8){a[0], a[1], a[2], a[3], c[0], c[1], c[2], c[3]};
-                    O[dvb] = __builtin_amdgcn_mfma_f32_32x32x16_bf16(vf, pb, O[dvb], 0, 0, 0); } }
-        }
-        if (t + 1 < NT) { const int ko = cur ? OFF_K0 : OFF_K1, vo = cur ? OFF_V0 : OFF_V1;
-            *(LAS u32x4*)(lds + ko + kwo) = kr0; *(LAS u32x4*)(lds + ko + kwo + 16) = kr1; *(LAS u32x4*)(lds + vo + vwo) = vr0; *(LAS u32x4*)(lds + vo + vwo + 16) = vr1; }
-        __syncthreads();
-    }
+    float m = 0.f, l = 0.f;
+    f32x16 SA0, SA1, SB0, SB1;
+    const f32x16 zero16 = {0.f, 0.f, 0.f, 0.f, 0.f, 0.f, 0.f, 0.f, 0.f, 0.f, 0.f, 0.f, 0.f, 0.f, 0.f, 0.f};
+#define ATT_SB() __builtin_amdgcn_sched_barrier(0)
+#define ATT_QK(S0_, S1_, kbufoff) do { const LAS unsigned char* kb_ = lds + (kbufoff); const LAS unsigned char* qb2_ = lds + OFF_Q + rg * 8192; \
+        bf16x8 kfa[4], kfb[4], qfr[4]; \
+        _Pragma("unroll") for (int d0 = 0; d0 < 4; ++d0) { kfa[d0] = *(const LAS bf16x8*)(kb_ + koff[d0]); kfb[d0] = *(const LAS bf16x8*)(kb_ + koff[d0] + 8192); qfr[d0] = *(const LAS bf16x8*)(qb2_ + koff[d0]); } \
+        ATT_SB(); \
+        S0_ = __builtin_amdgcn_mfma_f32_32x32x16_bf16(kfa[0], qfr[0], zero16, 0, 0, 0); S1_ = __builtin_amdgcn_mfma_f32_32x32x16_bf16(kfb[0], qfr[0], zero16, 0, 0, 0); \
+        _Pragma("unroll") for (int d0 = 1; d0 < 4; ++d0) { S0_ = __builtin_amdgcn_mfma_f32_32x32x16_bf16(kfa[d0], qfr[d0], S0_, 0, 0, 0); S1_ = __builtin_amdgcn_mfma_f32_32x32x16_bf16(kfb[d0], qfr[d0], S1_, 0, 0, 0); } } while (0)
+#define ATT_VLD(bank, ks) do { _Pragma("unroll") for (int dvb = 0; dvb < 4; ++dvb) { bank[dvb][0] = vtr(vb_ + (ks) * 4096 + vofs[dvb][0]); bank[dvb][1] = vtr(vb_ + (ks) * 4096 + vofs[dvb][1]); } } while (0)
+#define ATT_PV(bank, ks, C0, C1) do { const bf16x8 pb = pack8(((ks) < 2) ? C0 : C1, 8 * ((ks) & 1)); \
+        _Pragma("unroll") for (int dvb = 0; dvb < 4; ++dvb) { const bf16x8 vf = (bf16x8){bank[dvb][0][0], bank[dvb][0][1], bank[dvb][0][2], bank[dvb][0][3], bank[dvb][1][0], bank[dvb][1][1], bank[dvb][1][2], bank[dvb][1][3]}; \
+            O[dvb] = __builtin_amdgcn_mfma_f32_32x32x16_bf16(vf, pb, O[dvb], 0, 0, 0); } } while (0)
+#define ATT_STEP(C0, C1, N0, N1, t_) do { const int t = (t_); const int cur = t & 1; \
+        if (t + 2 < NT) ATT_ISSUE_K(t + 2, cur ? OFF_K1 : OFF_K0); \
+        if (t + 1 < NT) ATT_ISSUE_V(t + 1, cur ? OFF_V0 : OFF_V1); \
+        { \
+            const int k0 = t * 64; \
+            if (k0 + 154 > eq0) { const LAS float* bt_ = BT + (k0 - eq + 192 + 4 * hi); \
+                _Pragma("unroll") for (int r = 0; r < 16; ++r) { C0[r] += bt_[(r & 3) + 8 * (r >> 2)]; } \
+                ATT_SB(); \
+                _Pragma("unroll") for (int r = 0; r < 16; ++r) { C1[r] += bt_[32 + (r & 3) + 8 * (r >> 2)]; } } \
+            if (t >= NTw - 1) { const bool all_ = t >= NTw; _Pragma("unroll") for (int r = 0; r < 16; ++r) { if (r >= 8 || all_) C0[r] = NEG; C1[r] = NEG; } } \
+            if (__any(m != 0.f)) { _Pragma("unroll") for (int r = 0; r < 16; ++r) { C0[r] -= m; C1[r] -= m; } } \
+            float mx = max3f(C0[0], C1[0], C0[1]), mx2 = max3f(C1[1], C0[2], C1[2]); \
+            _Pragma("unroll") for (int r = 3; r < 15; r += 2) { mx = max3f(mx, C0[r], C1[r]); mx2 = max3f(mx2, C0[r + 1], C1[r + 1]); } \
+            mx = max3f(mx, mx2, C0[15]); mx = fmaxf(mx, C1[15]); \
+            mx = swapmax(mx); \
+            if (__any(mx > THR || (t == 0 && mx < -THR))) { const float dl = (t == 0) ? mx : fmaxf(mx, 0.f); m += dl; const float f = (t == 0) ? 1.f : __builtin_amdgcn_exp2f(-dl); l *= f; \
+                _Pragma("unroll") for (int r = 0; r < 16; ++r) { C0[r] -= dl; C1[r] -= dl; } \
+                _Pragma("unroll") for (int i = 0; i < 4; ++i) _Pragma("unroll") for (int r = 0; r < 16; ++r) O[i][r] *= f; } \
+        } \
+        ATT_SB(); \
+        if (t + 1 < NT) ATT_QK(N0, N1, cur ? OFF_K0 : OFF_K1); \
+        ATT_SB(); \
+        { \
+            const LAS unsigned char* vb_ = lds + (cur ? OFF_V1 : OFF_V0); \
+            s16x4 vA[4][2], vB[4][2]; \
+            ATT_VLD(vA, 0); \
+            ATT_SB(); \
+            float ls = 0.f; \
+            _Pragma("unroll") for (int r = 0; r < 16; ++r) { C0[r] = __builtin_amdgcn_exp2f(C0[r]); C1[r] = __builtin_amdgcn_exp2f(C1[r]); ls += C0[r] + C1[r]; } \
+            l += ls; \
+            ATT_SB(); \
+            ATT_VLD(vB, 1); ATT_SB(); ATT_PV(vA, 0, C0, C1); ATT_SB(); \
+            ATT_VLD(vA, 2); ATT_SB(); ATT_PV(vB, 1, C0, C1); ATT_SB(); \
+            ATT_VLD(vB, 3); ATT_SB(); ATT_PV(vA, 2, C0, C1); ATT_SB(); \
+            ATT_PV(vB, 3, C0, C1); \
+        } \
+        ATT_WAITBAR(); } while (0)
+    ATT_QK(SA0, SA1, OFF_K0);
+    ATT_WAITBAR();
+    for (int tt = 0; tt < NT; tt += 2) { ATT_STEP(SA0, SA1, SB0, SB1, tt); if (tt + 1 < NT) ATT_STEP(SB0, SB1, SA0, SA1, tt + 1); }
+#undef ATT_STEP
+#undef ATT_QK
+#undef ATT_VLD
+#undef ATT_PV
+#undef ATT_SB
+#undef ATT_WAITBAR
+#undef ATT_ISSUE_K
+#undef ATT_ISSUE_V
+#undef ATT_DMA
+    const int tid2_ = mk_tid(wv);
+    const int lane2 = tid2_ & 63, q32b = lane2 & 31, hib = lane2 >> 5;
+    float lam;
+    { float s1 = lq1[lane2] * lk1[lane2], s2 = lq2[lane2] * lk2[lane2]; s1 = wave_sum(s1); s2 = wave_sum(s2); lam = expf(s1) - expf(s2) + (layer_a == 0 ? 0.2f : 0.47071302f); }
     l = swapsum(l); const float inv = active ? 1.0f / l : 0.f;
     LAS float* xb = (LAS float*)(lds + rg * XB);
     if (mp == 1) { const float f = inv * lam;
 #pragma unroll
         for (int i = 0; i < 4; ++i)
 #pragma unroll
-            for (int r = 0; r < 16; ++r) xb[(i * 16 + r) * 64 + lane] = O[i][r] * f; }
+            for (int r = 0; r < 16; ++r) xb[(i * 16 + r) * 64 + lane2] = O[i][r] * f; }
     __syncthreads();
     if (mp == 0 && active) {
         float ss = 0.f;
 #pragma unroll
         for (int i = 0; i < 4; ++i)
 #pragma unroll
-            for (int r = 0; r < 16; ++r) { const float o = O[i][r] * inv - xb[(i * 16 + r) * 64 + lane]; O[i][r] = o; ss += o * o; }
+            for (int r = 0; r < 16; ++r) { const float o = O[i][r] * inv - xb[(i * 16 + r) * 64 + lane2]; O[i][r] = o; ss += o * o; }
         ss = swapsum(ss); const float rs = 1.0f / sqrtf(ss * (1.f / 128.f) + SUBLN_EPS);
         asm volatile("s_waitcnt lgkmcnt(0)" ::: "memory");
         LAS unsigned char* stg = (LAS unsigned char*)xb;
 #pragma unroll
         for (int i = 0; i < 4; ++i)
 #pragma unroll
-            for (int r4 = 0; r4 < 4; ++r4) { const int dv0 = 32 * i + 8 * r4 + 4 * hi; const f32x4 gg = *(const LAS f32x4*)(GT + dv0);
+            for (int r4 = 0; r4 < 4; ++r4) { const int dv0 = 32 * i + 8 * r4 + 4 * hib; const f32x4 gg = *(const LAS f32x4*)(GT + dv0);
                 u32x2 w; w.x = cvtpk(O[i][4 * r4] * rs * gg.x, O[i][4 * r4 + 1] * rs * gg.y); w.y = cvtpk(O[i][4 * r4 + 2] * rs * gg.z, O[i][4 * r4 + 3] * rs * gg.w);
-                *(LAS u32x2*)(stg + q32 * KSTR + dv0 * 2) = w; }
+                *(LAS u32x2*)(stg + q32b * KSTR + dv0 * 2) = w; }
         asm volatile("s_waitcnt lgkmcnt(0)" ::: "memory");
-        bf16* og = u.Q + (size_t)(128 * u.x + rg * 32) * 1024 + u.h * 128;
-#pragma unroll
-        for (int i = 0; i < 8; ++i) { const int row = i * 4 + (lane >> 4), c16 = lane & 15; const u32x4 v = *(const LAS u32x4*)(stg + row * KSTR + c16 * 16);
+        bf16* og = u.O + (size_t)(128 * u.x + rg * 32) * 1024 + u.h * 128;
+#pragma unroll
+        for (int i = 0; i < 8; ++i) { const int row = i * 4 + (lane2 >> 4), c16 = lane2 & 15; const u32x4 v = *(const LAS u32x4*)(stg + row * KSTR + c16 * 16);
             if (rg * 32 + row < vrows) *(u32x4*)(og + (size_t)row * 1024 + c16 * 8) = v; }
     }
     __syncthreads();
 }
 __device__ __forceinline__ void attn_phase(ArgsRef A, Frame& F, int a) {
-    const float lam_init = a == 0 ? 0.2f : 0.47071302f;
-    float s1 = A.in[12][a * 64 + F.lane] * A.in[13][a * 64 + F.lane], s2 = A.in[14][a * 64 + F.lane] * A.in[15][a * 64 + F.lane];
-    s1 = wave_sum(s1); s2 = wave_sum(s2);
-    const float lam = expf(s1) - expf(s2) + lam_init;
-    bf16* QB = (bf16*)(F.ws + WS_QB); const bf16* KX = (const bf16*)(F.ws + WS_KX); const bf16* VX = (const bf16*)(F.ws + WS_VX);
+    const bf16* QB = (const bf16*)(F.ws + WS_QB); bf16* OB = (bf16*)(F.ws + WS_XN); const bf16* KX = (const bf16*)(F.ws + WS_KX); const bf16* VX = (const bf16*)(F.ws + WS_VX);
     const bf16* KXS = (const bf16*)(F.ws + WS_KXS) + (size_t)a * KXS_LAYER; const bf16* VXS = (const bf16*)(F.ws + WS_VXS) + (size_t)a * KXS_LAYER;
-    { const int gt = blockIdx.x * 512 + F.tid;
+    { const int gt = blockIdx.x * 512 + mk_tid(F.wave);
       for (int i = gt; i < 65536; i += F.G * 512) { const int c4 = i & 255, r = (i >> 8) & 15, b = (i >> 12) & 7, kv = i >> 15;
           const f32x4 v = *(const f32x4*)((const float*)(F.ws + (kv ? WS_MFV : WS_MFK)) + r * 1024 + c4 * 4);
           *(f32x4*)(F.out + (kv ? OFF_VP : OFF_KP) + (size_t)a * 8 * EXT_P * 1024 + (size_t)(b * EXT_P + r) * 1024 + c4 * 4) = v; } }
     for (int n = F.vcu; n < 4168; n += F.G) {
         AUnit u; u.KM = (const bf16*)(F.ws + WS_KXM); u.VM = (const bf16*)(F.ws + WS_VXM);
-        if (n < 4096) { const int i = n >> 8, v = n & 255, bh = v >> 2, s = v & 3, j = i >> 1; int x = s + 4 * j; if (i & 1) x = 63 - x; const int b = bh >> 3;
-            u.K = KX + (size_t)b * EXT_P * 1024; u.V = VX + (size_t)b * EXT_P * 1024; u.Q = QB + (size_t)b * 8192 * 1024; u.P = 16; u.L = 8192; u.x = x; u.h = bh & 7; }
-        else if (n < 4160) { const int j = n - 4096, b = j >> 3; u.K = KXS + (size_t)b * EXT_S * 1024; u.V = VXS + (size_t)b * EXT_S * 1024; u.Q = QB + (size_t)(ROW_S + b * 64) * 1024; u.P = 1040; u.L = 64; u.x = 0; u.h = j & 7; }
-        else { u.K = (const bf16*)(F.ws + WS_KXM); u.V = (const bf16*)(F.ws + WS_VXM); u.Q = QB + (size_t)ROW_M * 1024; u.P = 0; u.L = 16; u.x = 0; u.h = n - 4160; }
-        attn_unit(F.lds, u, lam, lam_init, A.in[6], A.in[16] + a * 128);
+        if (n < 4096) { const int i = n >> 8, v = n & 255, c = v & 31, bh = (v >> 5) * 8 + (i >> 1); const int x = (i & 1) ? 63 - c : c; const int b = bh >> 3;
+            u.K = KX + (size_t)b * EXT_P * 1024; u.V = VX + (size_t)b * EXT_P * 1024; u.Q = QB + (size_t)b * 8192 * 1024; u.O = OB + (size_t)b * 8192 * 1024; u.P = 16; u.L = 8192; u.x = x; u.h = bh & 7; }
+        else if (n < 4160) { const int j = n - 4096, b = j >> 3; u.K = KXS + (size_t)b * EXT_S * 1024; u.V = VXS + (size_t)b * EXT_S * 1024; u.Q = QB + (size_t)(ROW_S + b * 64) * 1024; u.O = OB + (size_t)(ROW_S + b * 64) * 1024; u.P = 1040; u.L = 64; u.x = 0; u.h = j & 7; }
+        else { u.K = (const bf16*)(F.ws + WS_KXM); u.V = (const bf16*)(F.ws + WS_VXM); u.Q = QB + (size_t)ROW_M * 1024; u.O = OB + (size_t)ROW_M * 1024; u.P = 0; u.L = 16; u.x = 0; u.h = n - 4160; }
+        attn_unit(F.wave, F.lds, u, A.in[12] + a * 64, A.in[13] + a * 64, A.in[14] + a * 64, A.in[15] + a * 64, a, A.in[6], A.in[16] + a * 128);
     }
 }
 }
@@ -505,13 +548,14 @@
     if ((++_sp & 255u) == 0u) { if (xb_ld(&(bar)[XB_TMO])) break; if (_sp > XB_SPIN_CAP) { atomicAdd(&(bar)[XB_TMO], 1u); break; } } } } while (0)
 
 struct XcdBarrier {
-    unsigned* bar; unsigned x;
+    bool leader; unsigned* bar; unsigned x;
     volatile LAS unsigned* st;
 };
 
 __device__ __forceinline__ XcdBarrier xcd_barrier_post(unsigned* bar, volatile LAS unsigned* st) {
     XcdBarrier b; b.bar = bar; b.x = xb_xcc_id(); b.st = st;
-    if (threadIdx.x == 0) (void)xb_add(&bar[XB_XCNT(b.x)], 1u);
+    b.leader = (threadIdx.x == 0);
+    if (b.leader) (void)xb_add(&bar[XB_XCNT(b.x)], 1u);
     return b;
 }
 __device__ __forceinline__ void xcd_barrier_complete(unsigned* bar, unsigned x, unsigned& nloc, unsigned& nx) {
@@ -531,7 +575,7 @@
 __device__ __forceinline__ void xcd_barrier(const XcdBarrier& b) {
     asm volatile("s_waitcnt vmcnt(0)" ::: "memory");
     __syncthreads();
-    if (threadIdx.x == 0) {
+    if (b.leader) {
         unsigned* bar = b.bar;
         __builtin_amdgcn_s_waitcnt(0);
         unsigned nloc = b.st[0], nx = b.st[1];
@@ -557,11 +601,10 @@
     __syncthreads();
 }
 
-__device__ __forceinline__ void run_step(ArgsRef args, const int step) {
+__device__ __forceinline__ void run_step(ArgsRef args, const int step, const int wv) {
     extern __shared__ __attribute__((aligned(16))) unsigned char lds_raw[];
     Frame F;
-    int tid_ = threadIdx.x; asm volatile("" : "+v"(tid_));
-    F.lds = (LAS unsigned char*)lds_raw; F.tid = tid_; F.lane = F.tid & 63; F.wave = __builtin_amdgcn_readfirstlane(F.tid >> 6);
+    F.lds = (LAS unsigned char*)lds_raw; F.tid = 0; F.lane = 0; F.wave = wv;
     F.G = gridDim.x; { const int bx = blockIdx.x; F.vcu = (F.G % 8 == 0) ? (bx % 8) * (F.G / 8) + bx / 8 : bx; }
     F.out = args.out; F.ws = args.ws;
     bf16* XN = (bf16*)(F.ws + WS_XN); bf16* QB = (bf16*)(F.ws + WS_QB); bf16* YB = (bf16*)(F.ws + WS_YB); bf16* U = (bf16*)(F.ws + WS_U);
@@ -575,35 +618,44 @@
     else if (type == 1) {
         pg8::Gemm g{XN, (const bf16*)(F.ws + WS_WQKV) + (size_t)a * 3072 * D, MPAD, 3072, D, D, D, 0}; pg8::StaticOrder S; S.init(MPAD, 3072, F.G, (int)blockIdx.x);
         pg8::EpiQKV E{F.ws, F.out, a};
-        pg8::gemm_phase<pg8::EpiQKV, pg8::StaticOrder, true, true>(F.lds, g, S, E);
+        pg8::gemm_phase<pg8::EpiQKV, pg8::StaticOrder, true, true>(F.lds, g, S, E, mk_tid(F.wave));
     } else if (type == 2) { att::attn_phase(args, F, a); }
     else if (type == 3) { pool_phase(args, F, a); }
     else if (type == 4 || type == 7) {
         pg8::Gemm g;
         if (type == 7) g = pg8::Gemm{U, (const bf16*)(F.ws + WS_WDN) + (size_t)layer * D * FF, MPAD, D, FF, FF, FF, 0};
-        else if (attn) g = pg8::Gemm{QB, (const bf16*)(F.ws + WS_WO) + (size_t)a * D * D, MPAD, D, D, D, D, 0};
+        else if (attn) g = pg8::Gemm{XN, (const bf16*)(F.ws + WS_WO) + (size_t)a * D * D, MPAD, D, D, D, D, 0};
         else g = pg8::Gemm{QB, (const bf16*)(F.ws + WS_WPOOL) + (size_t)a * 4 * 65536, MPAD, D, 256, D, 256, 512};
         pg8::StaticOrder S; S.init(MPAD, D, F.G, (int)blockIdx.x);
         pg8::EpiBf16<0> E{YB, D};
-        pg8::gemm_phase<pg8::EpiBf16<0>, pg8::StaticOrder, true, true>(F.lds, g, S, E);
+        pg8::gemm_phase<pg8::EpiBf16<0>, pg8::StaticOrder, true, true>(F.lds, g, S, E, mk_tid(F.wave));
     } else if (type == 5) { fin_phase(args, F, layer == 0, args.in[8] + layer * D, args.in[9] + layer * D); }
     else if (type == 6) {
         pg8::Gemm g{XN, (const bf16*)(F.ws + WS_WUP) + (size_t)layer * D * FF, MPAD, FF, D, D, D, 0}; pg8::StaticOrder S; S.init(MPAD, FF, F.G, (int)blockIdx.x);
         pg8::EpiBf16<2> E{U, FF};
-        pg8::gemm_phase<pg8::EpiBf16<2>, pg8::StaticOrder, true, true>(F.lds, g, S, E);
+        pg8::gemm_phase<pg8::EpiBf16<2>, pg8::StaticOrder, true, true>(F.lds, g, S, E, mk_tid(F.wave));
     } else { fin_phase(args, F, false, args.in[10] + layer * D, layer < 3 ? args.in[7] + (layer + 1) * D : nullptr); }
 }
 __global__ void __launch_bounds__(512, 2) fwd_kernel(Args args_) {
     const int lo = args_.lo, hi = args_.hi;
+    const int wv = __builtin_amdgcn_readfirstlane((int)threadIdx.x >> 6);
     extern __shared__ __attribute__((aligned(16))) unsigned char lds_raw[];
     volatile LAS unsigned* bst = (volatile LAS unsigned*)((LAS unsigned char*)lds_raw + 131072);
     if (threadIdx.x < 2) bst[threadIdx.x] = 0u;
     __syncthreads();
     XcdBarrier bar = xcd_barrier_post((unsigned*)args_.ws + 4096, bst);
+    int probe_rep = 0; (void)probe_rep;
     for (int step = lo; step < hi; ++step) {
         const __attribute__((address_space(4))) Args* ap = (const __attribute__((address_space(4))) Args*)__builtin_amdgcn_kernarg_segment_ptr();
         asm volatile("" : "+s"(ap));
-        run_step(*ap, step);
+        run_step(*ap, step, wv);
+#if defined(PROBE_MASK)
+        {
+            int ty = 0; if (step > 0) { const int s = step - 1; const int k = s < 7 ? s : s < 13 ? s - 7 : s < 20 ? s - 13 : s - 20; const bool at = (s < 7) || (s >= 13 && s < 20);
+                ty = at ? (k == 0 ? 1 : k == 1 ? 2 : k == 2 ? 4 : k == 3 ? 5 : k == 4 ? 6 : k == 5 ? 7 : 8) : (k == 0 ? 3 : k == 1 ? 4 : k == 2 ? 5 : k == 3 ? 6 : k == 4 ? 7 : 8); }
+            if (((PROBE_MASK >> ty) & 1) && !probe_rep) { probe_rep = 1; --step; __syncthreads(); continue; }
+            probe_rep = 0; }
+#endif
         if (step + 1 < hi) { if (step == lo) { __threadfence(); cg::this_grid().sync(); } else xcd_barrier(bar); }
     }
 }
```
